# Kernel tuning notes

Hardware: AMD Instinct MI355X
Metric: run time of the kernel (lower is better)

Reference implementation:

```python
"""One inference step of a hybrid streaming encoder trunk (DEPTH layers, Hymba-style parallel head groups).

Per layer: x -> RMSNorm -> ONE combined input projection whose columns are partitioned into
  [c_q (Q_LORA) | c_kv (KV_LORA) | k_pe (QK_ROPE) | u (D_SSM)]
  * head group A: multi-head latent attention (DeepSeek-V3 style): q = RMSNorm(c_q) @ w_q_up -> 8 heads of
    (64 no-rope + 32 rotary) dims; latent = RMSNorm(c_kv) decompressed by w_kv_up into per-head k_nope / v;
    decoupled rotary key k_rope shared by all heads; block-causal chunk mask (CHUNK = 64 frames).
  * head group B: S5 diagonal complex state space: 32 channel groups of 16 channels, each driving one
    64-dim complex diagonal state (zero-order hold, per-group step), associative scan over positions,
    y = Re(C h) + D u, then GELU and a sigmoid GLU.
  group outputs are RMS-normalised, concatenated (512 + 512) and mapped by ONE output projection; residual add;
  then RMSNorm -> squared-ReLU MLP (4 * D_MODEL) -> residual add. One final RMSNorm after the trunk.

Inputs:
  x_prompt (BATCH, SEQ, D_MODEL)            first SEQ frames of BATCH new streams, positions 0..SEQ-1
  x_sample (DEC_BATCH, DEC_SEQ, D_MODEL)    next frames of DEC_BATCH running streams, positions PAST_LEN..
  cache_kv_latent (DEPTH, DEC_BATCH, PAST_LEN, KV_LORA)   normalised compressed KV latent of past frames
  cache_k_rope    (DEPTH, DEC_BATCH, PAST_LEN, QK_ROPE)   rotated decoupled key of past frames
  state_ssm_re, state_ssm_im (DEPTH, DEC_BATCH, N_SSM_GROUPS, SSM_STATE)  S5 state after the past frames
  weights with a leading DEPTH axis (g_final has none).
Returns (y_prompt (BATCH, SEQ, D_MODEL), y_sample (DEC_BATCH, DEC_SEQ, D_MODEL),
  new_kv_latent_prompt (DEPTH, BATCH, SEQ, KV_LORA), new_k_rope_prompt (DEPTH, BATCH, SEQ, QK_ROPE),
  new_ssm_re_prompt, new_ssm_im_prompt (DEPTH, BATCH, N_SSM_GROUPS, SSM_STATE),
  new_kv_latent_sample (DEPTH, DEC_BATCH, DEC_SEQ, KV_LORA), new_k_rope_sample (DEPTH, DEC_BATCH, DEC_SEQ, QK_ROPE),
  new_ssm_re_sample, new_ssm_im_sample (DEPTH, DEC_BATCH, N_SSM_GROUPS, SSM_STATE))
"""
import math
import jax
import jax.numpy as jnp
from jax import lax

D_MODEL = 1024
BATCH = 8
SEQ = 8192
DEPTH = 1
DEC_BATCH = 32
DEC_SEQ = 64
PAST_LEN = 4096

CHUNK = 64
Q_BLOCK = 128
D_MIX = D_MODEL
D_ATTN = D_MIX // 2
D_SSM = D_MIX - D_ATTN
N_HEADS = 8
QK_NOPE = 64
QK_ROPE = 32
V_DIM = D_ATTN // N_HEADS
KV_LORA = 256
Q_LORA = 768
ROPE_THETA = 10000.0
SSM_GROUP = 16
N_SSM_GROUPS = D_SSM // SSM_GROUP
SSM_STATE = 64
D_FF = 4 * D_MODEL
D_IN = Q_LORA + KV_LORA + QK_ROPE + D_SSM
SPLITS = (Q_LORA, Q_LORA + KV_LORA, Q_LORA + KV_LORA + QK_ROPE)
SOFTMAX_SCALE = (QK_NOPE + QK_ROPE) ** -0.5
EPS = 1e-6
NEG_INF = -1e30


def rmsnorm(x, g):
    xf = x.astype(jnp.float32)
    y = xf * lax.rsqrt(jnp.mean(xf * xf, axis=-1, keepdims=True) + EPS)
    return (y * g.astype(jnp.float32)).astype(x.dtype)


def apply_rope(x, pos):
    rdim = x.shape[-1]
    half = rdim // 2
    inv_freq = ROPE_THETA ** (-(jnp.arange(half, dtype=jnp.float32) * 2.0) / rdim)
    ang = pos.astype(jnp.float32)[:, None] * inv_freq[None, :]
    cos = jnp.cos(ang)[None, :, None, :]
    sin = jnp.sin(ang)[None, :, None, :]
    xf = x.astype(jnp.float32)
    x1, x2 = xf[..., :half], xf[..., half:]
    return jnp.concatenate([x1 * cos - x2 * sin, x1 * sin + x2 * cos], axis=-1).astype(x.dtype)


def chunk_attention(q, k, v, q_pos, k_pos):
    s = jnp.einsum("bqhd,bkhd->bhqk", q, k, preferred_element_type=jnp.float32) * SOFTMAX_SCALE
    visible = (k_pos[None, :] // CHUNK) <= (q_pos[:, None] // CHUNK)
    s = jnp.where(visible[None, None], s, NEG_INF)
    p = jax.nn.softmax(s, axis=-1)
    return jnp.einsum("bhqk,bkhd->bqhd", p.astype(v.dtype), v)


def mla_attention(q, k, v, q_pos, k_pos):
    bsz, t = q.shape[0], q.shape[1]
    if t <= Q_BLOCK:
        return chunk_attention(q, k, v, q_pos, k_pos)
    nb = t // Q_BLOCK
    qb = q.reshape(bsz, nb, Q_BLOCK, N_HEADS, q.shape[-1]).transpose(1, 0, 2, 3, 4)
    pb = q_pos.reshape(nb, Q_BLOCK)
    ob = lax.map(lambda args: chunk_attention(args[0], k, v, args[1], k_pos), (qb, pb))
    return ob.transpose(1, 0, 2, 3, 4).reshape(bsz, t, N_HEADS, V_DIM)


def s5_discretize(a_re, a_im, log_step):
    dt = jnp.exp(log_step.astype(jnp.float32))[:, None]
    lr, li = a_re.astype(jnp.float32), a_im.astype(jnp.float32)
    mag = jnp.exp(lr * dt)
    lb_re, lb_im = mag * jnp.cos(li * dt), mag * jnp.sin(li * dt)
    nr, ni = lb_re - 1.0, lb_im
    den = lr * lr + li * li
    coef_re = (nr * lr + ni * li) / den
    coef_im = (ni * lr - nr * li) / den
    return lb_re, lb_im, coef_re, coef_im


def _ssm_combine(e1, e2):
    a1r, a1i, b1r, b1i = e1
    a2r, a2i, b2r, b2i = e2
    return (a1r * a2r - a1i * a2i,
            a1r * a2i + a1i * a2r,
            a2r * b1r - a2i * b1i + b2r,
            a2r * b1i + a2i * b1r + b2i)


def s5_mixer(u, h0_re, h0_im, a_re, a_im, log_step, b_re, b_im, c_re, c_im, d_skip, w_glu):
    bsz, t, _ = u.shape
    f32 = jnp.float32
    lb_re, lb_im, coef_re, coef_im = s5_discretize(a_re, a_im, log_step)
    uf = u.astype(f32).reshape(bsz, t, N_SSM_GROUPS, SSM_GROUP)
    bu_re = jnp.einsum("btgp,gnp->btgn", uf, b_re.astype(f32))
    bu_im = jnp.einsum("btgp,gnp->btgn", uf, b_im.astype(f32))
    x_re = coef_re * bu_re - coef_im * bu_im
    x_im = coef_re * bu_im + coef_im * bu_re
    h0r, h0i = h0_re.astype(f32), h0_im.astype(f32)
    x_re = x_re.at[:, 0].add(lb_re * h0r - lb_im * h0i)
    x_im = x_im.at[:, 0].add(lb_re * h0i + lb_im * h0r)
    shape = (1, t, N_SSM_GROUPS, SSM_STATE)
    a_r = jnp.broadcast_to(lb_re, shape)
    a_i = jnp.broadcast_to(lb_im, shape)
    _, _, h_re, h_im = lax.associative_scan(_ssm_combine, (a_r, a_i, x_re, x_im), axis=1)
    y = (jnp.einsum("btgn,gpn->btgp", h_re, c_re.astype(f32))
         - jnp.einsum("btgn,gpn->btgp", h_im, c_im.astype(f32))
         + d_skip.astype(f32).reshape(N_SSM_GROUPS, SSM_GROUP) * uf)
    y = jax.nn.gelu(y.reshape(bsz, t, D_SSM))
    y = y * jax.nn.sigmoid(y @ w_glu.astype(f32))
    return y.astype(u.dtype), h_re[:, -1].astype(h0_re.dtype), h_im[:, -1].astype(h0_im.dtype)


def hybrid_layer(x, pos, past_latent, past_k_rope, past_pos, h0_re, h0_im,
                 g_mix, w_in, g_q_a, w_q_up, g_kv_a, w_kv_up, a_re, a_im, log_step,
                 b_re, b_im, c_re, c_im, d_skip, w_glu, g_attn_out, g_ssm_out, w_out,
                 g_mlp, w_up, w_down):
    bsz, t, _ = x.shape
    xn = rmsnorm(x, g_mix)
    c_q, c_kv, k_pe, u = jnp.split(xn @ w_in, SPLITS, axis=-1)
    q = (rmsnorm(c_q, g_q_a) @ w_q_up).reshape(bsz, t, N_HEADS, QK_NOPE + QK_ROPE)
    q = jnp.concatenate([q[..., :QK_NOPE], apply_rope(q[..., QK_NOPE:], pos)], axis=-1)
    latent = rmsnorm(c_kv, g_kv_a)
    k_rope = apply_rope(k_pe[:, :, None, :], pos)[:, :, 0, :]
    if past_latent is None:
        all_latent, all_k_rope, k_pos = latent, k_rope, pos
    else:
        all_latent = jnp.concatenate([past_latent, latent], axis=1)
        all_k_rope = jnp.concatenate([past_k_rope, k_rope], axis=1)
        k_pos = jnp.concatenate([past_pos, pos], axis=0)
    tk = all_latent.shape[1]
    kv = (all_latent @ w_kv_up).reshape(bsz, tk, N_HEADS, QK_NOPE + V_DIM)
    k = jnp.concatenate(
        [kv[..., :QK_NOPE], jnp.broadcast_to(all_k_rope[:, :, None, :], (bsz, tk, N_HEADS, QK_ROPE))],
        axis=-1)
    v = kv[..., QK_NOPE:]
    attn = mla_attention(q, k, v, pos, k_pos).reshape(bsz, t, D_ATTN)
    ssm, h_re, h_im = s5_mixer(u, h0_re, h0_im, a_re, a_im, log_step,
                               b_re, b_im, c_re, c_im, d_skip, w_glu)
    mixed = jnp.concatenate([rmsnorm(attn, g_attn_out), rmsnorm(ssm, g_ssm_out)], axis=-1) @ w_out
    h = x + mixed
    hn = rmsnorm(h, g_mlp)
    h = h + jnp.square(jax.nn.relu(hn @ w_up)) @ w_down
    return h, latent, k_rope, h_re, h_im


def setup_inputs(seed: int = 0) -> dict:
    key = jax.random.key(seed)
    ks = jax.random.split(key, 32)
    f32 = jnp.float32
    nrm = lambda k, shape, scale: jax.random.normal(k, shape, f32) * scale
    gain = lambda k, shape: 1.0 + 0.01 * jax.random.normal(k, shape, f32)
    L, G, N, P = DEPTH, N_SSM_GROUPS, SSM_STATE, SSM_GROUP
    n_idx = jnp.arange(N, dtype=f32)
    a_re = -0.5 + 0.01 * jax.random.normal(ks[6], (L, G, N), f32)
    a_im = math.pi * n_idx[None, None, :] + 0.01 * jax.random.normal(ks[7], (L, G, N), f32)
    log_step = jax.random.uniform(ks[8], (L, G), f32, math.log(1e-3), math.log(1e-1))
    return {
        "x_prompt": nrm(ks[0], (BATCH, SEQ, D_MODEL), 1.0),
        "x_sample": nrm(ks[1], (DEC_BATCH, DEC_SEQ, D_MODEL), 1.0),
        "cache_kv_latent": nrm(ks[2], (L, DEC_BATCH, PAST_LEN, KV_LORA), 1.0),
        "cache_k_rope": nrm(ks[3], (L, DEC_BATCH, PAST_LEN, QK_ROPE), 1.0),
        "state_ssm_re": nrm(ks[4], (L, DEC_BATCH, G, N), 0.5),
        "state_ssm_im": nrm(ks[5], (L, DEC_BATCH, G, N), 0.5),
        "g_mix": gain(ks[9], (L, D_MODEL)),
        "w_in": nrm(ks[10], (L, D_MODEL, D_IN), D_MODEL ** -0.5),
        "g_q_a": gain(ks[11], (L, Q_LORA)),
        "w_q_up": nrm(ks[12], (L, Q_LORA, N_HEADS * (QK_NOPE + QK_ROPE)), Q_LORA ** -0.5),
        "g_kv_a": gain(ks[13], (L, KV_LORA)),
        "w_kv_up": nrm(ks[14], (L, KV_LORA, N_HEADS * (QK_NOPE + V_DIM)), KV_LORA ** -0.5),
        "a_re": a_re,
        "a_im": a_im,
        "log_step": log_step,
        "b_re": nrm(ks[15], (L, G, N, P), (2 * P) ** -0.5),
        "b_im": nrm(ks[16], (L, G, N, P), (2 * P) ** -0.5),
        "c_re": nrm(ks[17], (L, G, P, N), N ** -0.5),
        "c_im": nrm(ks[18], (L, G, P, N), N ** -0.5),
        "d_skip": nrm(ks[19], (L, D_SSM), 1.0),
        "w_glu": nrm(ks[20], (L, D_SSM, D_SSM), D_SSM ** -0.5),
        "g_attn_out": gain(ks[21], (L, D_ATTN)),
        "g_ssm_out": gain(ks[22], (L, D_SSM)),
        "w_out": nrm(ks[23], (L, D_MIX, D_MODEL), D_MIX ** -0.5),
        "g_mlp": gain(ks[24], (L, D_MODEL)),
        "w_up": nrm(ks[25], (L, D_MODEL, D_FF), D_MODEL ** -0.5),
        "w_down": nrm(ks[26], (L, D_FF, D_MODEL), D_FF ** -0.5),
        "g_final": gain(ks[27], (D_MODEL,)),
    }


def reference(x_prompt, x_sample, cache_kv_latent, cache_k_rope, state_ssm_re, state_ssm_im,
              g_mix, w_in, g_q_a, w_q_up, g_kv_a, w_kv_up, a_re, a_im, log_step,
              b_re, b_im, c_re, c_im, d_skip, w_glu, g_attn_out, g_ssm_out, w_out,
              g_mlp, w_up, w_down, g_final):
    layer_weights = (g_mix, w_in, g_q_a, w_q_up, g_kv_a, w_kv_up, a_re, a_im, log_step,
                     b_re, b_im, c_re, c_im, d_skip, w_glu, g_attn_out, g_ssm_out, w_out,
                     g_mlp, w_up, w_down)

    def trunk(x, pos, past_latent, past_k_rope, past_pos, h0_re, h0_im):
        lat_out, kr_out, hr_out, hi_out = [], [], [], []
        for layer in range(DEPTH):
            w_l = [w[layer] for w in layer_weights]
            x, lat, kr, hr, hi = hybrid_layer(
                x, pos,
                None if past_latent is None else past_latent[layer],
                None if past_k_rope is None else past_k_rope[layer],
                past_pos, h0_re[layer], h0_im[layer], *w_l)
            lat_out.append(lat)
            kr_out.append(kr)
            hr_out.append(hr)
            hi_out.append(hi)
        return (rmsnorm(x, g_final), jnp.stack(lat_out), jnp.stack(kr_out),
                jnp.stack(hr_out), jnp.stack(hi_out))

    bp, tp = x_prompt.shape[0], x_prompt.shape[1]
    pos_p = jnp.arange(tp, dtype=jnp.int32)
    h0p = jnp.zeros((DEPTH, bp, N_SSM_GROUPS, SSM_STATE), state_ssm_re.dtype)
    y_prompt, lat_p, kr_p, hr_p, hi_p = trunk(x_prompt, pos_p, None, None, None, h0p, h0p)

    past = cache_kv_latent.shape[2]
    ts = x_sample.shape[1]
    past_pos = jnp.arange(past, dtype=jnp.int32)
    pos_s = past + jnp.arange(ts, dtype=jnp.int32)
    y_sample, lat_s, kr_s, hr_s, hi_s = trunk(x_sample, pos_s, cache_kv_latent, cache_k_rope,
                                              past_pos, state_ssm_re, state_ssm_im)
    return (y_prompt, y_sample, lat_p, kr_p, hr_p, hi_p, lat_s, kr_s, hr_s, hi_s)
```

## Files before the change

### kernel.hip

```cpp
#include <hip/hip_runtime.h>
#include <hip/hip_cooperative_groups.h>
#include <stdint.h>
#include <cstdio>
namespace cg = cooperative_groups;
#define DI __device__ __forceinline__

typedef unsigned short bf16_t;
typedef short bf16x8 __attribute__((ext_vector_type(8)));
typedef float f32x16 __attribute__((ext_vector_type(16)));
typedef float f32x4 __attribute__((ext_vector_type(4)));
typedef unsigned u32x4 __attribute__((ext_vector_type(4)));
typedef unsigned u32x2 __attribute__((ext_vector_type(2)));

constexpr int NTP = 65536, NTS = 2048, NT = NTP + NTS, NK = NTP + 32 * 4160;
constexpr int SKS = 4160;
constexpr size_t OFF_Y = 0;
constexpr size_t OFF_LATP = (size_t)NT * 1024;
constexpr size_t OFF_KRP = OFF_LATP + (size_t)NTP * 256;
constexpr size_t OFF_HRP = OFF_KRP + (size_t)NTP * 32;
constexpr size_t OFF_HIP = OFF_HRP + 8 * 32 * 64;
constexpr size_t OFF_LATS = OFF_HIP + 8 * 32 * 64;
constexpr size_t OFF_KRS = OFF_LATS + (size_t)NTS * 256;
constexpr size_t OFF_HRS = OFF_KRS + (size_t)NTS * 32;
constexpr size_t OFF_HIS = OFF_HRS + 32 * 32 * 64;
constexpr size_t VT_S_OFF = (size_t)8 * 512 * 8192;
constexpr float EPS = 1e-6f;
constexpr int LDS_BYTES = 66560;
constexpr int NPHASE = 10;
constexpr int AQT = 1, NQQ = 128 / (4 / (64 / (32 * AQT)));

struct Params {
  const float* in[28];
  float* out;
  bf16_t *WinT, *WqT, *WkT, *WvT, *WgT, *WoT, *WuT, *WdT, *BbT, *CcT;
  float2 *lam, *lam64, *rope;
  float *rstd_x, *cq_part, *ckv_part, *attn_part, *ssm_part, *h_part, *out_part;
  int* counters;
  float2 *E, *S;
  bf16_t *Kn, *Vt, *Q, *latb, *krb, *ub, *ssm_y, *mix, *xb, *cq, *hb, *act;
  float* ckv_raw;
  int ph_lo, ph_hi;
};

DI int tid() { int t = __builtin_amdgcn_workitem_id_x(); asm volatile("" : "+v"(t)); return t; }
DI unsigned pk_bf16(float lo, float hi) { unsigned r; asm("v_cvt_pk_bf16_f32 %0, %1, %2" : "=v"(r) : "v"(lo), "v"(hi)); return r; }
DI bf16_t f2bf(float x) { return (bf16_t)(pk_bf16(x, 0.f) & 0xffffu); }
DI float bf2f(bf16_t v) { return __uint_as_float(((unsigned)v) << 16); }
DI int crow(int i, int hh) { return (i & 3) + 8 * (i >> 2) + 4 * hh; }
DI const float* xrow(const Params& p, int row) { return row < NTP ? p.in[0] + (size_t)row * 1024 : p.in[1] + (size_t)(row - NTP) * 1024; }
DI int pos_of(int row) { return row < NTP ? (row & 8191) : 4096 + ((row - NTP) & 63); }
DI int kr_of(int row) { return row < NTP ? row : NTP + ((row - NTP) >> 6) * SKS + 4096 + ((row - NTP) & 63); }
#define MFMA32(a, b, c) __builtin_amdgcn_mfma_f32_32x32x16_bf16((a), (b), (c), 0, 0, 0)
#define MFMA16(a, b, c) __builtin_amdgcn_mfma_f32_16x16x32_bf16((a), (b), (c), 0, 0, 0)

DI void sincos_d(double x, double& s4, double& c4) {
  double k = rint(x * 0.15915494309189535);
  double rr = fma(-k, 6.283185307179586, x);
  rr = fma(-k, 2.4492935982947064e-16, rr);
  double y = rr * 0.25, y2 = y * y;
  double s = y * (1 - y2 / 6 * (1 - y2 / 20 * (1 - y2 / 42 * (1 - y2 / 72 * (1 - y2 / 110 * (1 - y2 / 156 * (1 - y2 / 210)))))));
  double c = 1 - y2 / 2 * (1 - y2 / 12 * (1 - y2 / 30 * (1 - y2 / 56 * (1 - y2 / 90 * (1 - y2 / 132 * (1 - y2 / 182))))));
  double s2 = 2 * s * c, c2 = 1 - 2 * s * s;
  s4 = 2 * s2 * c2; c4 = 1 - 2 * s2 * s2;
}

DI void gemm_core(const bf16_t* __restrict__ A, int lda, const bf16_t* __restrict__ B, int ldb, int nk,
                  int m0, int n0, char* lds, f32x16 (&acc)[2][2], int midk, const float* ratio) {
  const int t = tid(), lane = t & 63, wid = t >> 6, wm = wid >> 1, wn = wid & 1;
  const int r = lane & 31, hh = lane >> 5;
  const int lc = t & 7, lr = t >> 3;
  const unsigned woff = lr * 128 + ((lc ^ ((lr >> 1) & 7)) << 4);
  const bf16_t* ga = A + (size_t)(m0 + lr) * lda + lc * 8;
  const bf16_t* gb = B + (size_t)(n0 + lr) * ldb + lc * 8;
  char* sA = lds; char* sB = lds + 32768;
  u32x4 ra[4], rb[4];
#pragma unroll
  for (int i = 0; i < 4; ++i) { ra[i] = *(const u32x4*)(ga + (size_t)(32 * i) * lda); rb[i] = *(const u32x4*)(gb + (size_t)(32 * i) * ldb); }
#pragma unroll
  for (int i = 0; i < 4; ++i) { *(u32x4*)(sA + woff + i * 4096) = ra[i]; *(u32x4*)(sB + woff + i * 4096) = rb[i]; }
#pragma unroll
  for (int a = 0; a < 2; ++a)
#pragma unroll
    for (int b = 0; b < 2; ++b)
#pragma unroll
      for (int i = 0; i < 16; ++i) acc[a][b][i] = 0.f;
  __syncthreads();
  const int rsw = (r >> 1) & 7;
  const unsigned aoff = (wm * 64 + r) * 128, boff = (wn * 64 + r) * 128;
  for (int kt = 0; kt < nk; ++kt) {
    const int cur = kt & 1;
    const bool more = (kt + 1 < nk);
    if (more) {
      const bf16_t* ga2 = ga + (kt + 1) * 64; const bf16_t* gb2 = gb + (kt + 1) * 64;
#pragma unroll
      for (int i = 0; i < 4; ++i) { ra[i] = *(const u32x4*)(ga2 + (size_t)(32 * i) * lda); rb[i] = *(const u32x4*)(gb2 + (size_t)(32 * i) * ldb); }
    }
    if (midk && kt == midk) {
#pragma unroll
      for (int mt = 0; mt < 2; ++mt)
#pragma unroll
        for (int i = 0; i < 16; ++i) { const float f = ratio[wm * 64 + mt * 32 + crow(i, hh)]; acc[mt][0][i] *= f; acc[mt][1][i] *= f; }
    }
    const char* cA = sA + cur * 16384; const char* cB = sB + cur * 16384;
#pragma unroll
    for (int ks = 0; ks < 4; ++ks) {
      const unsigned co = (((ks * 2 + hh) ^ rsw) << 4);
      const bf16x8 a0 = *(const bf16x8*)(cA + aoff + co), a1 = *(const bf16x8*)(cA + aoff + 4096 + co);
      const bf16x8 b0 = *(const bf16x8*)(cB + boff + co), b1 = *(const bf16x8*)(cB + boff + 4096 + co);
      acc[0][0] = MFMA32(a0, b0, acc[0][0]); acc[0][1] = MFMA32(a0, b1, acc[0][1]);
      acc[1][0] = MFMA32(a1, b0, acc[1][0]); acc[1][1] = MFMA32(a1, b1, acc[1][1]);
    }
    if (more) {
      char* nA = sA + (cur ^ 1) * 16384; char* nB = sB + (cur ^ 1) * 16384;
#pragma unroll
      for (int i = 0; i < 4; ++i) { *(u32x4*)(nA + woff + i * 4096) = ra[i]; *(u32x4*)(nB + woff + i * 4096) = rb[i]; }
    }
    __syncthreads();
  }
}

DI void rowscale_load(float* rs, const float* src, int np, float inv_dim, int m0) {
  const int t = tid();
  if (t < 128) {
    const int row = m0 + t;
    if (np == 0) rs[t] = src[row];
    else { float s = 0.f; for (int j = 0; j < np; ++j) s += src[(size_t)row * np + j]; rs[t] = rsqrtf(s * inv_dim + EPS); }
  }
}
DI float half_reduce(float s) {
  s += __shfl_xor(s, 1); s += __shfl_xor(s, 2); s += __shfl_xor(s, 4); s += __shfl_xor(s, 8); s += __shfl_xor(s, 16); return s;
}

#define EPI_IDS int t = tid(); asm volatile("" : "+v"(t)); const int lane = t & 63, wid = t >> 6, wm = wid >> 1, wn = wid & 1, r = lane & 31, hh = lane >> 5; (void)lane; (void)wid; (void)wm; (void)wn; (void)r; (void)hh;
#define GEMM_IDS const int t = tid(), lane = t & 63, wid = t >> 6, wm = wid >> 1, wn = wid & 1, r = lane & 31, hh = lane >> 5; (void)t; (void)wm; (void)wn; (void)r; (void)hh;

DI void transpose_tile(const float* __restrict__ src, int ld, int K, int kt, int nt, int job, const float* g0, const float* g1, bf16_t* __restrict__ dst, char* lds) {
  bf16_t* tile = (bf16_t*)lds;
  const int t = tid(), nl = t & 63, kq = t >> 6;
  const int n = nt * 64 + nl;
  int c = n;
  if (job == 0) { c = n < 1024 ? n : (n < 1536 ? 1056 + (n - 1024) : (n < 1568 ? 1024 + (n - 1536) : -1)); }
  else if (job == 2) c = (n >> 6) * 128 + (n & 63);
  else if (job == 3) c = (n >> 6) * 128 + 64 + (n & 63);
#pragma unroll 4
  for (int pass = 0; pass < 16; ++pass) {
    const int kl = pass * 4 + kq, k = kt * 64 + kl;
    float v = 0.f;
    if (c >= 0) {
      v = src[(size_t)k * ld + c];
      if (g0) { const float g = (g1 && k >= 512) ? g1[k - 512] : g0[k]; v *= g; }
    }
    tile[nl * 66 + kl] = f2bf(v);
  }
  __syncthreads();
  const int kl = t & 63;
#pragma unroll 4
  for (int pass = 0; pass < 16; ++pass) { const int nl2 = pass * 4 + kq; dst[(size_t)(nt * 64 + nl2) * K + kt * 64 + kl] = tile[nl2 * 66 + kl]; }
  __syncthreads();
}

DI void phase0(const Params& p, char* lds) {
  const int t = tid(), nb = gridDim.x, bid = blockIdx.x, lane = t & 63, wid = t >> 6;
  if (bid == 0 && t < 64) p.counters[t] = 0;
  for (int ti = bid; ti < 2992; ti += nb) {
    int job, base, nNt, ld, K; const float* src; const float* g0 = nullptr; const float* g1 = nullptr; bf16_t* dst;
    if (ti < 416) { job = 0; base = 0; nNt = 26; ld = 1568; K = 1024; src = p.in[7]; g0 = p.in[6]; dst = p.WinT; }
    else if (ti < 560) { job = 1; base = 416; nNt = 12; ld = 768; K = 768; src = p.in[9]; g0 = p.in[8]; dst = p.WqT; }
    else if (ti < 592) { job = 2; base = 560; nNt = 8; ld = 1024; K = 256; src = p.in[11]; dst = p.WkT; }
    else if (ti < 624) { job = 3; base = 592; nNt = 8; ld = 1024; K = 256; src = p.in[11]; dst = p.WvT; }
    else if (ti < 688) { job = 4; base = 624; nNt = 8; ld = 512; K = 512; src = p.in[20]; dst = p.WgT; }
    else if (ti < 944) { job = 5; base = 688; nNt = 16; ld = 1024; K = 1024; src = p.in[23]; g0 = p.in[21]; g1 = p.in[22]; dst = p.WoT; }
    else if (ti < 1968) { job = 6; base = 944; nNt = 64; ld = 4096; K = 1024; src = p.in[25]; g0 = p.in[24]; dst = p.WuT; }
    else { job = 7; base = 1968; nNt = 16; ld = 1024; K = 4096; src = p.in[26]; dst = p.WdT; }
    const int tile = ti - base;
    transpose_tile(src, ld, K, tile / nNt, tile % nNt, job, g0, g1, dst, lds);
  }
  for (int row = bid * 4 + wid; row < NT; row += nb * 4) {
    const float* x = xrow(p, row);
    f32x4 v[4]; float ss = 0.f;
#pragma unroll
    for (int j = 0; j < 4; ++j) { v[j] = *(const f32x4*)(x + lane * 4 + 256 * j); ss += v[j][0] * v[j][0] + v[j][1] * v[j][1] + v[j][2] * v[j][2] + v[j][3] * v[j][3]; }
    ss += __shfl_xor(ss, 32); ss = half_reduce(ss);
#pragma unroll
    for (int j = 0; j < 4; ++j) { u32x2 w; w.x = pk_bf16(v[j][0], v[j][1]); w.y = pk_bf16(v[j][2], v[j][3]); *(u32x2*)(p.xb + (size_t)row * 1024 + lane * 4 + 256 * j) = w; }
    if (lane == 0) p.rstd_x[row] = rsqrtf(ss * (1.f / 1024.f) + EPS);
  }
  const int gt = bid * 256 + t, ngt = nb * 256;
  for (int v = gt; v < 32 * 4096 * 32; v += ngt) {
    const size_t e0 = (size_t)v * 8; const int b = (int)(e0 >> 20), rem = (int)(e0 & 1048575), tt = rem >> 8, c = rem & 255;
    const f32x4 a = *(const f32x4*)(p.in[2] + e0), bq = *(const f32x4*)(p.in[2] + e0 + 4);
    u32x4 w; w.x = pk_bf16(a[0], a[1]); w.y = pk_bf16(a[2], a[3]); w.z = pk_bf16(bq[0], bq[1]); w.w = pk_bf16(bq[2], bq[3]);
    *(u32x4*)(p.latb + (size_t)(NTP + b * SKS + tt) * 256 + c) = w;
  }
  for (int v = gt; v < 32 * 4096 * 4; v += ngt) {
    const size_t e0 = (size_t)v * 8; const int b = (int)(e0 >> 17), rem = (int)(e0 & 131071), tt = rem >> 5, c = rem & 31;
    const f32x4 a = *(const f32x4*)(p.in[3] + e0), bq = *(const f32x4*)(p.in[3] + e0 + 4);
    u32x4 w; w.x = pk_bf16(a[0], a[1]); w.y = pk_bf16(a[2], a[3]); w.z = pk_bf16(bq[0], bq[1]); w.w = pk_bf16(bq[2], bq[3]);
    *(u32x4*)(p.krb + (size_t)(NTP + b * SKS + tt) * 32 + c) = w;
  }
  if (gt < 2048) {
    const int g = gt >> 6, n = gt & 63;
    const double dt = exp((double)p.in[14][g]);
    const double lr = p.in[12][gt], li = p.in[13][gt];
    const double mag = exp(lr * dt); double s, c; sincos_d(li * dt, s, c);
    const double lbr = mag * c, lbi = mag * s;
    const double nr = lbr - 1.0, ni = lbi, den = lr * lr + li * li;
    const double cr = (nr * lr + ni * li) / den, ci = (ni * lr - nr * li) / den;
    p.lam[gt] = make_float2((float)lbr, (float)lbi);
    const double mag64 = exp(64.0 * lr * dt); sincos_d(64.0 * li * dt, s, c);
    p.lam64[gt] = make_float2((float)(mag64 * c), (float)(mag64 * s));
    for (int q = 0; q < 16; ++q) {
      const double br = p.in[15][(size_t)gt * 16 + q], bi = p.in[16][(size_t)gt * 16 + q];
      p.BbT[(size_t)(g * 128 + n) * 16 + q] = f2bf((float)(cr * br - ci * bi));
      p.BbT[(size_t)(g * 128 + 64 + n) * 16 + q] = f2bf((float)(cr * bi + ci * br));
      p.CcT[(size_t)(g * 16 + q) * 128 + n] = f2bf(p.in[17][(size_t)(g * 16 + q) * 64 + n]);
      p.CcT[(size_t)(g * 16 + q) * 128 + 64 + n] = f2bf(-p.in[18][(size_t)(g * 16 + q) * 64 + n]);
    }
  }
  for (int e = gt; e < 8192 * 16; e += ngt) {
    const int pos = e >> 4, i = e & 15;
    const float inv = (float)exp(-(double)i * (9.210340371976184 / 16.0));
    const float ang = (float)pos * inv;
    double s, c; sincos_d((double)ang, s, c);
    p.rope[e] = make_float2((float)c, (float)s);
  }
}

DI void phase1(const Params& p, char* lds) {
  float* rs = (float*)(lds + 65536);
  const int ntiles = 528 * 13;
  for (int ti = blockIdx.x; ti < ntiles; ti += gridDim.x) {
    const int tm = ti / 13, tn = ti % 13, m0 = tm * 128, n0 = tn * 128;
    __syncthreads();
    rowscale_load(rs, p.rstd_x, 0, 0.f, m0);
    f32x16 acc[2][2];
    gemm_core(p.xb, 1024, p.WinT, 1024, 16, m0, n0, lds, acc, 0, nullptr);
    { EPI_IDS
    if (tn < 8) {
#pragma unroll
      for (int mt = 0; mt < 2; ++mt)
#pragma unroll
        for (int i = 0; i < 16; ++i) {
          const int rl = wm * 64 + mt * 32 + crow(i, hh), row = m0 + rl;
          const float sc = rs[rl];
          const float v0 = acc[mt][0][i] * sc, v1 = acc[mt][1][i] * sc;
          const int c0 = n0 + wn * 64 + r;
          if (tn < 6) { bf16_t* d = p.cq + (size_t)row * 768 + c0; d[0] = f2bf(v0); d[32] = f2bf(v1); }
          else { float* d = p.ckv_raw + (size_t)row * 256 + (c0 - 768); d[0] = v0; d[32] = v1; }
          const float s = half_reduce(v0 * v0 + v1 * v1);
          if (r == 0) { if (tn < 6) p.cq_part[(size_t)row * 12 + tn * 2 + wn] = s; else p.ckv_part[(size_t)row * 4 + (tn - 6) * 2 + wn] = s; }
        }
    } else if (tn < 12) {
#pragma unroll
      for (int mt = 0; mt < 2; ++mt)
#pragma unroll
        for (int i = 0; i < 16; ++i) {
          const int rl = wm * 64 + mt * 32 + crow(i, hh), row = m0 + rl;
          const float sc = rs[rl];
          bf16_t* d = p.ub + (size_t)row * 512 + (n0 - 1024) + wn * 64 + r;
          d[0] = f2bf(acc[mt][0][i] * sc); d[32] = f2bf(acc[mt][1][i] * sc);
        }
    } else if (wn == 0) {
#pragma unroll
      for (int mt = 0; mt < 2; ++mt)
#pragma unroll
        for (int i = 0; i < 16; ++i) {
          const int rl = wm * 64 + mt * 32 + crow(i, hh), row = m0 + rl;
          const float v0 = acc[mt][0][i] * rs[rl];
          const float other = __shfl_xor(v0, 16);
          const float2 cs = p.rope[pos_of(row) * 16 + (r & 15)];
          const float o = (r < 16) ? (v0 * cs.x - other * cs.y) : (other * cs.y + v0 * cs.x);
          float* dst = row < NTP ? p.out + OFF_KRP + (size_t)row * 32 : p.out + OFF_KRS + (size_t)(row - NTP) * 32;
          dst[r] = o;
          p.krb[(size_t)kr_of(row) * 32 + r] = f2bf(o);
        }
    }
    }
  }
}

DI void ssm_chunk(const Params& p, int row0, int g, float& hr, float& hi, bool write_y, char* lds_w) {
  const int lane = tid() & 63, r = lane & 31, hh = lane >> 5;
  const float2 lm = p.lam[g * 64 + lane];
  bf16x8 bfr[4];
#pragma unroll
  for (int nt = 0; nt < 4; ++nt) bfr[nt] = *(const bf16x8*)(p.BbT + (size_t)(g * 128 + nt * 32 + r) * 16 + hh * 8);
  const int fr = lane & 15, fq = lane >> 4;
  bf16x8 cfr[4];
#pragma unroll
  for (int ks = 0; ks < 4; ++ks) cfr[ks] = *(const bf16x8*)(p.CcT + (size_t)(g * 16 + fr) * 128 + ks * 32 + fq * 8);
  const float dsk = p.in[19][g * 16 + fr];
#pragma unroll 1
  for (int sub = 0; sub < 2; ++sub) {
    const int rb = row0 + sub * 32;
    const bf16x8 uf = *(const bf16x8*)(p.ub + (size_t)(rb + r) * 512 + g * 16 + hh * 8);
    f32x16 z; for (int i = 0; i < 16; ++i) z[i] = 0.f;
    const f32x16 x0 = MFMA32(uf, bfr[0], z), x1 = MFMA32(uf, bfr[1], z), x2 = MFMA32(uf, bfr[2], z), x3 = MFMA32(uf, bfr[3], z);
    float xr0[16], xr1[16], xi0[16], xi1[16];
#pragma unroll
    for (int i = 0; i < 16; ++i) {
      const float sre = hh ? x0[i] : x1[i];
      const float rre = __shfl_xor(sre, 32);
      const float sim = hh ? x2[i] : x3[i];
      const float rim = __shfl_xor(sim, 32);
      xr0[i] = hh ? rre : x0[i]; xr1[i] = hh ? x1[i] : rre;
      xi0[i] = hh ? rim : x2[i]; xi1[i] = hh ? x3[i] : rim;
    }
    bf16_t* Hs = (bf16_t*)lds_w;
#pragma unroll
    for (int m = 0; m < 4; ++m) {
#pragma unroll
      for (int half = 0; half < 2; ++half) {
#pragma unroll
        for (int jj = 0; jj < 4; ++jj) {
          const int i = 4 * m + jj, tt = 8 * m + 4 * half + jj;
          const float xr = half ? xr1[i] : xr0[i], xi = half ? xi1[i] : xi0[i];
          const float nr = lm.x * hr - lm.y * hi + xr;
          const float ni = lm.x * hi + lm.y * hr + xi;
          hr = nr; hi = ni;
          if (write_y) { Hs[tt * 136 + lane] = f2bf(hr); Hs[tt * 136 + 64 + lane] = f2bf(hi); }
        }
      }
    }
    if (write_y) {
      asm volatile("s_waitcnt lgkmcnt(0)" ::: "memory");
      __builtin_amdgcn_wave_barrier();
#pragma unroll
      for (int mt = 0; mt < 2; ++mt) {
        f32x4 y = {0.f, 0.f, 0.f, 0.f};
#pragma unroll
        for (int ks = 0; ks < 4; ++ks) {
          const bf16x8 hf = *(const bf16x8*)(Hs + (mt * 16 + fr) * 136 + ks * 32 + fq * 8);
          y = MFMA16(hf, cfr[ks], y);
        }
#pragma unroll
        for (int j = 0; j < 4; ++j) {
          const int row = rb + mt * 16 + fq * 4 + j;
          const float u = bf2f(p.ub[(size_t)row * 512 + g * 16 + fr]);
          const float v = y[j] + dsk * u;
          const float zz = 0.7978845608028654f * (v + 0.044715f * v * v * v);
          const float th = 1.f - 2.f / (__expf(2.f * zz) + 1.f);
          p.ssm_y[(size_t)row * 512 + g * 16 + fr] = f2bf(0.5f * v * (1.f + th));
        }
      }
      asm volatile("s_waitcnt lgkmcnt(0)" ::: "memory");
      __builtin_amdgcn_wave_barrier();
    }
  }
}

DI void phase2(const Params& p, char* lds) {
  const int lane = tid() & 63, wid = tid() >> 6;
  const int nb = gridDim.x, bid = blockIdx.x;
  for (int row = bid * 4 + wid; row < NT; row += nb * 4) {
    const f32x4 v = *(const f32x4*)(p.ckv_raw + (size_t)row * 256 + lane * 4);
    const f32x4 pp = *(const f32x4*)(p.ckv_part + (size_t)row * 4);
    const float rstd = rsqrtf((pp[0] + pp[1] + pp[2] + pp[3]) * (1.f / 256.f) + EPS);
    const f32x4 g = *(const f32x4*)(p.in[10] + lane * 4);
    f32x4 o; o[0] = v[0] * rstd * g[0]; o[1] = v[1] * rstd * g[1]; o[2] = v[2] * rstd * g[2]; o[3] = v[3] * rstd * g[3];
    float* dst = row < NTP ? p.out + OFF_LATP + (size_t)row * 256 : p.out + OFF_LATS + (size_t)(row - NTP) * 256;
    *(f32x4*)(dst + lane * 4) = o;
    u32x2 w; w.x = pk_bf16(o[0], o[1]); w.y = pk_bf16(o[2], o[3]);
    *(u32x2*)(p.latb + (size_t)kr_of(row) * 256 + lane * 4) = w;
  }
  for (int it = bid * 4 + wid; it < 8 * 128 * 32; it += nb * 4) {
    const int g = it & 31, c = (it >> 5) & 127, b = it >> 12;
    float hr = 0.f, hi = 0.f;
    ssm_chunk(p, b * 8192 + c * 64, g, hr, hi, false, lds + wid * 8704);
    p.E[(size_t)it * 64 + lane] = make_float2(hr, hi);
  }
  float* rs = (float*)(lds + 65536);
  for (int ti = bid; ti < 528 * 6; ti += nb) {
    const int tm = ti / 6, tn = ti % 6, m0 = tm * 128, n0 = tn * 128;
    __syncthreads();
    rowscale_load(rs, p.cq_part, 12, 1.f / 768.f, m0);
    f32x16 acc[2][2];
    gemm_core(p.cq, 768, p.WqT, 768, 12, m0, n0, lds, acc, 0, nullptr);
    int t2 = tid(); asm volatile("" : "+v"(t2)); const int lane2 = t2 & 63, wid2 = t2 >> 6, wm = wid2 >> 1, wn = wid2 & 1, r = lane2 & 31, hh = lane2 >> 5;
    const float qs = 0.10206207261596577f * 1.4426950408889634f;
#pragma unroll
    for (int mt = 0; mt < 2; ++mt)
#pragma unroll
      for (int nt = 0; nt < 2; ++nt) {
        const int cb = n0 + wn * 64 + nt * 32;
        const bool isrope = (cb % 96) == 64;
#pragma unroll
        for (int i = 0; i < 16; ++i) {
          const int rl = wm * 64 + mt * 32 + crow(i, hh), row = m0 + rl;
          float v = acc[mt][nt][i] * rs[rl];
          if (isrope) {
            const float other = __shfl_xor(v, 16);
            const float2 cs = p.rope[pos_of(row) * 16 + (r & 15)];
            v = (r < 16) ? (v * cs.x - other * cs.y) : (other * cs.y + v * cs.x);
          }
          p.Q[(size_t)row * 768 + cb + r] = f2bf(v * qs);
        }
      }
  }
}

DI void phase3(const Params& p, char* lds) {
  const int lane = tid() & 63, wid = tid() >> 6;
  const int nb = gridDim.x, bid = blockIdx.x;
  for (int it = bid * 4 + wid; it < 256; it += nb * 4) {
    const int b = it >> 5, g = it & 31;
    const float2 l64 = p.lam64[g * 64 + lane];
    float sr = 0.f, si = 0.f;
    for (int c = 0; c < 128; ++c) {
      const size_t idx = ((size_t)((b * 128 + c) * 32 + g)) * 64 + lane;
      p.S[idx] = make_float2(sr, si);
      const float2 e = p.E[idx];
      const float nr = l64.x * sr - l64.y * si + e.x, ni = l64.x * si + l64.y * sr + e.y;
      sr = nr; si = ni;
    }
  }
  for (int ti = bid; ti < 1552 * 4; ti += nb) {
    const int tm = ti >> 2, tn = ti & 3, m0 = tm * 128, n0 = tn * 128;
    f32x16 acc[2][2];
    gemm_core(p.latb, 256, p.WkT, 256, 4, m0, n0, lds, acc, 0, nullptr);
    int t2 = tid(); asm volatile("" : "+v"(t2)); const int lane2 = t2 & 63, wid2 = t2 >> 6, wm = wid2 >> 1, wn = wid2 & 1, r = lane2 & 31, hh = lane2 >> 5;
#pragma unroll
    for (int mt = 0; mt < 2; ++mt)
#pragma unroll
      for (int nt = 0; nt < 2; ++nt)
#pragma unroll
        for (int i = 0; i < 16; ++i) {
          const int row = m0 + wm * 64 + mt * 32 + crow(i, hh);
          p.Kn[(size_t)row * 512 + n0 + wn * 64 + nt * 32 + r] = f2bf(acc[mt][nt][i]);
        }
  }
  for (int ti = bid; ti < 1552 * 4; ti += nb) {
    const int tn = ti >> 2, tm = ti & 3, m0 = tm * 128, n0 = tn * 128;
    f32x16 acc[2][2];
    gemm_core(p.WvT, 256, p.latb, 256, 4, m0, n0, lds, acc, 0, nullptr);
    int t2 = tid(); asm volatile("" : "+v"(t2)); const int lane2 = t2 & 63, wid2 = t2 >> 6, wm = wid2 >> 1, wn = wid2 & 1, r = lane2 & 31, hh = lane2 >> 5;
#pragma unroll
    for (int nt = 0; nt < 2; ++nt) {
      const int kr = n0 + wn * 64 + nt * 32 + r;
      size_t cbase; int S;
      if (kr < NTP) { cbase = (size_t)(kr >> 13) * 512 * 8192 + (kr & 8191); S = 8192; }
      else { const int k2 = kr - NTP, b = k2 / SKS, tt = k2 - b * SKS; cbase = VT_S_OFF + (size_t)b * 512 * SKS + tt; S = SKS; }
#pragma unroll
      for (int mt = 0; mt < 2; ++mt)
#pragma unroll
        for (int i = 0; i < 16; ++i) {
          const int hd = m0 + wm * 64 + mt * 32 + crow(i, hh);
          p.Vt[cbase + (size_t)hd * S] = f2bf(acc[mt][nt][i]);
        }
    }
  }
}

template <int QT>
DI void attn_item(const Params& p, int kind, int b, int h, int qq, char* lds) {
  const int t = tid(), lane = t & 63, wid = t >> 6, r = lane & 31, hh = lane >> 5;
  int qrow0, nkb_w, nkb_max, S; size_t kr0; const bf16_t* vt_base;
  constexpr int RW = 32 * QT, WPC = 64 / RW, CPB = 4 / WPC;
  if (kind == 0) {
    const int c = qq * CPB + wid / WPC; qrow0 = b * 8192 + c * 64 + (wid % WPC) * RW; nkb_w = c + 1; nkb_max = qq * CPB + CPB; kr0 = (size_t)b * 8192; S = 8192;
    vt_base = p.Vt + (size_t)(b * 8 + h) * 64 * 8192;
  } else {
    qrow0 = NTP + b * 64 + (wid % WPC) * RW; nkb_w = (wid < WPC) ? 65 : 0; nkb_max = 65; kr0 = (size_t)NTP + (size_t)b * SKS; S = SKS;
    vt_base = p.Vt + VT_S_OFF + (size_t)(b * 8 + h) * 64 * SKS;
  }
  bf16x8 qf[QT][6];
#pragma unroll
  for (int qt = 0; qt < QT; ++qt)
#pragma unroll
    for (int ks = 0; ks < 6; ++ks) qf[qt][ks] = *(const bf16x8*)(p.Q + (size_t)(qrow0 + qt * 32 + r) * 768 + h * 96 + ks * 16 + hh * 8);
  f32x16 o[2][QT];
  float mrun[QT], lrun[QT];
#pragma unroll
  for (int qt = 0; qt < QT; ++qt) { mrun[qt] = -1e30f; lrun[qt] = 0.f;
#pragma unroll
    for (int dt = 0; dt < 2; ++dt)
#pragma unroll
      for (int i = 0; i < 16; ++i) o[dt][qt][i] = 0.f; }
  const int kkey = t >> 3, kc = t & 7;
  const int rkey = t >> 2, rc = t & 3;
  const int vd = t >> 3, vc = t & 7;
  const bf16_t* gk = p.Kn + (kr0 + kkey) * 512 + h * 64 + kc * 8;
  const bf16_t* gr = p.krb + (kr0 + rkey) * 32 + rc * 8;
  const bf16_t* gv = vt_base + (size_t)vd * S + vc * 8;
  const unsigned kw0 = kkey * 208 + kc * 16, kw1 = kw0 + 32 * 208, rw = rkey * 208 + 128 + rc * 16;
  const unsigned vlo = vd * 144 + (vc >> 1) * 32 + (vc & 1) * 8, vhi = vlo + 16;
  constexpr int KB = 13312, VB = 9216, BUF = KB + VB;
  u32x4 k0r, k1r, rr, v0r, v1r;
  k0r = *(const u32x4*)gk; k1r = *(const u32x4*)(gk + 32 * 512); rr = *(const u32x4*)gr;
  v0r = *(const u32x4*)gv; v1r = *(const u32x4*)(gv + (size_t)32 * S);
  __syncthreads();
  {
    char* kb_ = lds; char* vb_ = lds + KB;
    *(u32x4*)(kb_ + kw0) = k0r; *(u32x4*)(kb_ + kw1) = k1r; *(u32x4*)(kb_ + rw) = rr;
    *(u32x2*)(vb_ + vlo) = (u32x2){v0r.x, v0r.y}; *(u32x2*)(vb_ + vhi) = (u32x2){v0r.z, v0r.w};
    *(u32x2*)(vb_ + vlo + 32 * 144) = (u32x2){v1r.x, v1r.y}; *(u32x2*)(vb_ + vhi + 32 * 144) = (u32x2){v1r.z, v1r.w};
  }
  __syncthreads();
  for (int kb = 0; kb < nkb_max; ++kb) {
    const int cur = kb & 1;
    const bool more = kb + 1 < nkb_max;
    if (more) {
      const size_t ko = (size_t)(kb + 1) * 64;
      k0r = *(const u32x4*)(gk + ko * 512); k1r = *(const u32x4*)(gk + (ko + 32) * 512); rr = *(const u32x4*)(gr + ko * 32);
      v0r = *(const u32x4*)(gv + ko); v1r = *(const u32x4*)(gv + (size_t)32 * S + ko);
    }
    if (kb < nkb_w) {
      const char* kt_ = lds + cur * BUF; const char* vt_ = kt_ + KB;
      f32x16 st[2][QT];
#pragma unroll
      for (int kt = 0; kt < 2; ++kt)
#pragma unroll
        for (int qt = 0; qt < QT; ++qt)
#pragma unroll
          for (int i = 0; i < 16; ++i) st[kt][qt][i] = 0.f;
#pragma unroll
      for (int ks = 0; ks < 6; ++ks)
#pragma unroll
        for (int kt = 0; kt < 2; ++kt) {
          const bf16x8 kf = *(const bf16x8*)(kt_ + (kt * 32 + r) * 208 + ks * 32 + hh * 16);
#pragma unroll
          for (int qt = 0; qt < QT; ++qt) st[kt][qt] = MFMA32(kf, qf[qt][ks], st[kt][qt]);
        }
      bf16x8 pb[2][QT][2];
#pragma unroll
      for (int qt = 0; qt < QT; ++qt) {
        float mx = mrun[qt];
#pragma unroll
        for (int kt = 0; kt < 2; ++kt)
#pragma unroll
          for (int i = 0; i < 16; ++i) mx = fmaxf(mx, st[kt][qt][i]);
        mx = fmaxf(mx, __shfl_xor(mx, 32));
        const float alpha = __builtin_amdgcn_exp2f(mrun[qt] - mx);
        mrun[qt] = mx;
        float ls = 0.f;
#pragma unroll
        for (int kt = 0; kt < 2; ++kt) {
#pragma unroll
          for (int i = 0; i < 16; ++i) { const float pv = __builtin_amdgcn_exp2f(st[kt][qt][i] - mx); ls += pv; st[kt][qt][i] = pv; }
#pragma unroll
          for (int s2 = 0; s2 < 2; ++s2) {
            u32x4 w;
            w.x = pk_bf16(st[kt][qt][8 * s2 + 0], st[kt][qt][8 * s2 + 1]); w.y = pk_bf16(st[kt][qt][8 * s2 + 2], st[kt][qt][8 * s2 + 3]);
            w.z = pk_bf16(st[kt][qt][8 * s2 + 4], st[kt][qt][8 * s2 + 5]); w.w = pk_bf16(st[kt][qt][8 * s2 + 6], st[kt][qt][8 * s2 + 7]);
            pb[kt][qt][s2] = __builtin_bit_cast(bf16x8, w);
          }
        }
        lrun[qt] = lrun[qt] * alpha + ls;
#pragma unroll
        for (int dt = 0; dt < 2; ++dt)
#pragma unroll
          for (int i = 0; i < 16; ++i) o[dt][qt][i] *= alpha;
      }
#pragma unroll
      for (int dt = 0; dt < 2; ++dt)
#pragma unroll
        for (int kt = 0; kt < 2; ++kt)
#pragma unroll
          for (int s2 = 0; s2 < 2; ++s2) {
            const bf16x8 vf = *(const bf16x8*)(vt_ + (dt * 32 + r) * 144 + (kt * 2 + s2) * 32 + hh * 16);
#pragma unroll
            for (int qt = 0; qt < QT; ++qt) o[dt][qt] = MFMA32(vf, pb[kt][qt][s2], o[dt][qt]);
          }
    }
    if (more) {
      char* kb_ = lds + (cur ^ 1) * BUF; char* vb_ = kb_ + KB;
      *(u32x4*)(kb_ + kw0) = k0r; *(u32x4*)(kb_ + kw1) = k1r; *(u32x4*)(kb_ + rw) = rr;
      *(u32x2*)(vb_ + vlo) = (u32x2){v0r.x, v0r.y}; *(u32x2*)(vb_ + vhi) = (u32x2){v0r.z, v0r.w};
      *(u32x2*)(vb_ + vlo + 32 * 144) = (u32x2){v1r.x, v1r.y}; *(u32x2*)(vb_ + vhi + 32 * 144) = (u32x2){v1r.z, v1r.w};
    }
    __syncthreads();
  }
  if (nkb_w > 0) {
#pragma unroll
    for (int qt = 0; qt < QT; ++qt) {
      const float lt = lrun[qt] + __shfl_xor(lrun[qt], 32);
      const float inv = 1.f / lt;
      const int row = qrow0 + qt * 32 + r;
      float ss = 0.f;
#pragma unroll
      for (int dt = 0; dt < 2; ++dt)
#pragma unroll
        for (int i4 = 0; i4 < 4; ++i4) {
          const float a0 = o[dt][qt][4 * i4] * inv, a1 = o[dt][qt][4 * i4 + 1] * inv, a2 = o[dt][qt][4 * i4 + 2] * inv, a3 = o[dt][qt][4 * i4 + 3] * inv;
          ss += a0 * a0 + a1 * a1 + a2 * a2 + a3 * a3;
          u32x2 w; w.x = pk_bf16(a0, a1); w.y = pk_bf16(a2, a3);
          *(u32x2*)(p.mix + (size_t)row * 1024 + h * 64 + dt * 32 + 8 * i4 + 4 * hh) = w;
        }
      ss += __shfl_xor(ss, 32);
      if (hh == 0) p.attn_part[(size_t)row * 8 + h] = ss;
    }
  }
}

DI void phase4(const Params& p, char* lds) {
  const int t = tid(), lane = t & 63, wid = t >> 6;
  const int nb = gridDim.x, bid = blockIdx.x;
  int* nxt = (int*)(lds + 65536);
  for (;;) {
    __syncthreads();
    if (t == 0) *nxt = atomicAdd(p.counters, 1);
    __syncthreads();
    const int it = *nxt;
    if (it >= 256 + 64 * NQQ) break;
    if (it < 256) attn_item<AQT>(p, 1, it >> 3, it & 7, 0, lds);
    else { const int j = it - 256; const int qq = NQQ - 1 - (j >> 6), bh = j & 63; attn_item<AQT>(p, 0, bh >> 3, bh & 7, qq, lds); }
  }
  __syncthreads();
  for (int it = bid * 4 + wid; it < 8 * 128 * 32 + 1024; it += nb * 4) {
    if (it < 8 * 128 * 32) {
      const int g = it & 31, c = (it >> 5) & 127, b = it >> 12;
      const float2 s0 = p.S[(size_t)it * 64 + lane];
      float hr = s0.x, hi = s0.y;
      ssm_chunk(p, b * 8192 + c * 64, g, hr, hi, true, lds + wid * 8704);
      if (c == 127) { p.out[OFF_HRP + (size_t)(b * 32 + g) * 64 + lane] = hr; p.out[OFF_HIP + (size_t)(b * 32 + g) * 64 + lane] = hi; }
    } else {
      const int j = it - 8 * 128 * 32, g = j & 31, b = j >> 5;
      float hr = p.in[4][(size_t)(b * 32 + g) * 64 + lane], hi = p.in[5][(size_t)(b * 32 + g) * 64 + lane];
      ssm_chunk(p, NTP + b * 64, g, hr, hi, true, lds + wid * 8704);
      p.out[OFF_HRS + (size_t)(b * 32 + g) * 64 + lane] = hr; p.out[OFF_HIS + (size_t)(b * 32 + g) * 64 + lane] = hi;
    }
  }
}

DI void phase5(const Params& p, char* lds) {
  for (int ti = blockIdx.x; ti < 528 * 4; ti += gridDim.x) {
    const int tm = ti >> 2, tn = ti & 3, m0 = tm * 128, n0 = tn * 128;
    f32x16 acc[2][2];
    gemm_core(p.ssm_y, 512, p.WgT, 512, 8, m0, n0, lds, acc, 0, nullptr);
    { EPI_IDS
#pragma unroll
    for (int mt = 0; mt < 2; ++mt)
#pragma unroll
      for (int i = 0; i < 16; ++i) {
        const int row = m0 + wm * 64 + mt * 32 + crow(i, hh);
        float ss = 0.f;
#pragma unroll
        for (int nt = 0; nt < 2; ++nt) {
          const int col = n0 + wn * 64 + nt * 32 + r;
          const float y = bf2f(p.ssm_y[(size_t)row * 512 + col]);
          const float o = y / (1.f + __expf(-acc[mt][nt][i]));
          ss += o * o;
          p.mix[(size_t)row * 1024 + 512 + col] = f2bf(o);
        }
        ss = half_reduce(ss);
        if (r == 0) p.ssm_part[(size_t)row * 8 + tn * 2 + wn] = ss;
      }
    }
  }
}

DI void phase6(const Params& p, char* lds) {
  float* rsS = (float*)(lds + 65536); float* ratio = rsS + 128;
  for (int ti = blockIdx.x; ti < 528 * 8; ti += gridDim.x) {
    const int tm = ti >> 3, tn = ti & 7, m0 = tm * 128, n0 = tn * 128;
    __syncthreads();
    if (tid() < 128) {
      const int t = tid(); const int row = m0 + t; float sa = 0.f, sb = 0.f;
      for (int j = 0; j < 8; ++j) { sa += p.attn_part[(size_t)row * 8 + j]; sb += p.ssm_part[(size_t)row * 8 + j]; }
      const float ra = rsqrtf(sa * (1.f / 512.f) + EPS), rb = rsqrtf(sb * (1.f / 512.f) + EPS);
      rsS[t] = rb; ratio[t] = ra / rb;
    }
    f32x16 acc[2][2];
    gemm_core(p.mix, 1024, p.WoT, 1024, 16, m0, n0, lds, acc, 8, ratio);
    { EPI_IDS
#pragma unroll
    for (int mt = 0; mt < 2; ++mt)
#pragma unroll
      for (int i = 0; i < 16; ++i) {
        const int rl = wm * 64 + mt * 32 + crow(i, hh), row = m0 + rl;
        const float sc = rsS[rl];
        const float* xr = xrow(p, row);
        float ss = 0.f;
#pragma unroll
        for (int nt = 0; nt < 2; ++nt) {
          const int col = n0 + wn * 64 + nt * 32 + r;
          const float hv = xr[col] + acc[mt][nt][i] * sc;
          ss += hv * hv;
          p.out[OFF_Y + (size_t)row * 1024 + col] = hv;
          p.hb[(size_t)row * 1024 + col] = f2bf(hv);
        }
        ss = half_reduce(ss);
        if (r == 0) p.h_part[(size_t)row * 16 + tn * 2 + wn] = ss;
      }
    }
  }
}

DI void phase7(const Params& p, char* lds) {
  float* rs = (float*)(lds + 65536);
  for (int ti = blockIdx.x; ti < 528 * 32; ti += gridDim.x) {
    const int tm = ti >> 5, tn = ti & 31, m0 = tm * 128, n0 = tn * 128;
    __syncthreads();
    rowscale_load(rs, p.h_part, 16, 1.f / 1024.f, m0);
    f32x16 acc[2][2];
    gemm_core(p.hb, 1024, p.WuT, 1024, 16, m0, n0, lds, acc, 0, nullptr);
    { EPI_IDS
#pragma unroll
    for (int mt = 0; mt < 2; ++mt)
#pragma unroll
      for (int i = 0; i < 16; ++i) {
        const int rl = wm * 64 + mt * 32 + crow(i, hh), row = m0 + rl;
        const float sc = rs[rl];
#pragma unroll
        for (int nt = 0; nt < 2; ++nt) {
          const float v = fmaxf(acc[mt][nt][i] * sc, 0.f);
          p.act[(size_t)row * 4096 + n0 + wn * 64 + nt * 32 + r] = f2bf(v * v);
        }
      }
    }
  }
}

DI void phase8(const Params& p, char* lds) {
  for (int ti = blockIdx.x; ti < 528 * 8; ti += gridDim.x) {
    const int tm = ti >> 3, tn = ti & 7, m0 = tm * 128, n0 = tn * 128;
    f32x16 acc[2][2];
    gemm_core(p.act, 4096, p.WdT, 4096, 64, m0, n0, lds, acc, 0, nullptr);
    { EPI_IDS
#pragma unroll
    for (int mt = 0; mt < 2; ++mt)
#pragma unroll
      for (int i = 0; i < 16; ++i) {
        const int row = m0 + wm * 64 + mt * 32 + crow(i, hh);
        float ss = 0.f;
#pragma unroll
        for (int nt = 0; nt < 2; ++nt) {
          const size_t idx = OFF_Y + (size_t)row * 1024 + n0 + wn * 64 + nt * 32 + r;
          const float ov = p.out[idx] + acc[mt][nt][i];
          ss += ov * ov;
          p.out[idx] = ov;
        }
        ss = half_reduce(ss);
        if (r == 0) p.out_part[(size_t)row * 16 + tn * 2 + wn] = ss;
      }
    }
  }
}

DI void phase9(const Params& p) {
  const int t = tid(), lane = t & 63, wid = t >> 6;
  for (int row = blockIdx.x * 4 + wid; row < NT; row += gridDim.x * 4) {
    float s = 0.f;
    for (int j = 0; j < 16; ++j) s += p.out_part[(size_t)row * 16 + j];
    const float rstd = rsqrtf(s * (1.f / 1024.f) + EPS);
    float* y = p.out + OFF_Y + (size_t)row * 1024;
#pragma unroll
    for (int j = 0; j < 4; ++j) {
      f32x4 v = *(const f32x4*)(y + lane * 4 + 256 * j);
      const f32x4 g = *(const f32x4*)(p.in[27] + lane * 4 + 256 * j);
      v[0] *= rstd * g[0]; v[1] *= rstd * g[1]; v[2] *= rstd * g[2]; v[3] *= rstd * g[3];
      *(f32x4*)(y + lane * 4 + 256 * j) = v;
    }
  }
}

template <bool COOP>
__global__ void __launch_bounds__(256, 2) mega(Params p) {
  __shared__ __attribute__((aligned(16))) char lds[LDS_BYTES];
  for (int ph = p.ph_lo; ph < p.ph_hi; ++ph) {
#ifdef ONLY_PHASE
    if (ph != ONLY_PHASE) continue;
#endif
    switch (ph) {
      case 0: phase0(p, lds); break;
      case 1: phase1(p, lds); break;
      case 2: phase2(p, lds); break;
      case 3: phase3(p, lds); break;
      case 4: phase4(p, lds); break;
      case 5: phase5(p, lds); break;
      case 6: phase6(p, lds); break;
      case 7: phase7(p, lds); break;
      case 8: phase8(p, lds); break;
      default: phase9(p); break;
    }
    if (COOP) { if (ph + 1 < p.ph_hi) cg::this_grid().sync(); }
  }
}

static size_t al256(size_t x) { return (x + 255) & ~(size_t)255; }

extern "C" void kernel_launch(void* const* d_in, const int* in_sizes, int n_in, void* d_out, int out_size, void* d_ws, size_t ws_size, hipStream_t stream) {
  Params p{};
  for (int i = 0; i < 28; ++i) p.in[i] = (const float*)d_in[i];
  p.out = (float*)d_out;
  char* base = (char*)d_ws; size_t off = 0;
  auto take = [&](size_t bytes) { char* q = base + off; off = al256(off + bytes); return q; };
  p.WinT = (bf16_t*)take((size_t)1664 * 1024 * 2);
  p.WqT = (bf16_t*)take((size_t)768 * 768 * 2);
  p.WkT = (bf16_t*)take((size_t)512 * 256 * 2);
  p.WvT = (bf16_t*)take((size_t)512 * 256 * 2);
  p.WgT = (bf16_t*)take((size_t)512 * 512 * 2);
  p.WoT = (bf16_t*)take((size_t)1024 * 1024 * 2);
  p.WuT = (bf16_t*)take((size_t)4096 * 1024 * 2);
  p.WdT = (bf16_t*)take((size_t)1024 * 4096 * 2);
  p.BbT = (bf16_t*)take((size_t)32 * 128 * 16 * 2);
  p.CcT = (bf16_t*)take((size_t)32 * 16 * 128 * 2);
  p.lam = (float2*)take(2048 * 8);
  p.lam64 = (float2*)take(2048 * 8);
  p.rope = (float2*)take((size_t)8192 * 16 * 8);
  p.rstd_x = (float*)take((size_t)NT * 4);
  p.cq_part = (float*)take((size_t)NT * 12 * 4);
  p.ckv_part = (float*)take((size_t)NT * 4 * 4);
  p.attn_part = (float*)take((size_t)NT * 8 * 4);
  p.ssm_part = (float*)take((size_t)NT * 8 * 4);
  p.h_part = (float*)take((size_t)NT * 16 * 4);
  p.out_part = (float*)take((size_t)NT * 16 * 4);
  p.counters = (int*)take(256);
  p.E = (float2*)take((size_t)8 * 128 * 32 * 64 * 8);
  p.S = (float2*)take((size_t)8 * 128 * 32 * 64 * 8);
  const size_t a0 = off;
  p.Kn = (bf16_t*)take((size_t)NK * 512 * 2);
  const size_t aVt = off;
  p.Vt = (bf16_t*)take((size_t)NK * 512 * 2);
  p.Q = (bf16_t*)take((size_t)NT * 768 * 2);
  p.latb = (bf16_t*)take((size_t)NK * 256 * 2);
  p.krb = (bf16_t*)take((size_t)NK * 32 * 2);
  p.ub = (bf16_t*)take((size_t)NT * 512 * 2);
  const size_t aSsmY = off;
  p.ssm_y = (bf16_t*)take((size_t)NT * 512 * 2);
  p.mix = (bf16_t*)take((size_t)NT * 1024 * 2);
  const size_t total = off;
  p.xb = (bf16_t*)(base + a0);
  p.cq = (bf16_t*)(base + aVt);
  p.ckv_raw = (float*)(base + aVt + al256((size_t)NT * 768 * 2));
  p.act = (bf16_t*)(base + a0);
  const size_t aHb = a0 + al256((size_t)NT * 4096 * 2);
  p.hb = (bf16_t*)(base + aHb);
  if (aHb + (size_t)NT * 1024 * 2 > aSsmY || total > ws_size) { fprintf(stderr, "workspace layout error: total %zu ws %zu\n", total, ws_size); return; }

  const int MULTI = 1;
  if (MULTI) {
    for (int ph = 0; ph < NPHASE; ++ph) {
      p.ph_lo = ph; p.ph_hi = ph + 1;
      hipLaunchKernelGGL(mega<false>, dim3(512), dim3(256), 0, stream, p);
    }
  } else {
    static int grid_blocks = 0;
    if (!grid_blocks) {
      int dev = 0, cus = 0, per_cu = 0;
      hipGetDevice(&dev);
      hipDeviceGetAttribute(&cus, hipDeviceAttributeMultiprocessorCount, dev);
      hipOccupancyMaxActiveBlocksPerMultiprocessor(&per_cu, mega<true>, 256, 0);
      grid_blocks = cus * per_cu;
    }
    p.ph_lo = 0; p.ph_hi = NPHASE;
    void* args[] = {&p};
    hipError_t e = hipLaunchCooperativeKernel((void*)mega<true>, dim3(grid_blocks), dim3(256), args, 0, stream);
    if (e != hipSuccess) fprintf(stderr, "cooperative launch failed: %s (grid %d)\n", hipGetErrorString(e), grid_blocks);
  }
}
```

Before: 5.208 ms.

## Stream GEMM tiles persistently, vectorize epilogues, and switch to a single cooperative launch

Adds a persistent gemm_stream helper that prefetches the next tile's operands and row scales during the last k-steps of the current tile, and uses it in the projection, MLP-up and MLP-down phases with grouped tile orders. The MFMA operand order is swapped so each lane holds four contiguous columns of a row, which lets epilogues write packed bf16x4 and float4 values. The activation buffer gets a blocked layout for the down projection. The host now issues a single cooperative launch with a custom atomic grid barrier in place of ten separate launches, and some double-precision exp calls are replaced by float expf. This removes launch gaps and tile-boundary stalls, but risks spin-barrier overhead and a small loss of precision in the SSM and rope tables.

After: 5.441 ms. 1.04x slower.

```diff
diff --git a/kernel.hip b/kernel.hip
--- a/kernel.hip
+++ b/kernel.hip
@@ -25,7 +25,7 @@
 constexpr size_t OFF_HIS = OFF_HRS + 32 * 32 * 64;
 constexpr size_t VT_S_OFF = (size_t)8 * 512 * 8192;
 constexpr float EPS = 1e-6f;
-constexpr int LDS_BYTES = 66560;
+constexpr int LDS_BYTES = 67584;
 constexpr int NPHASE = 10;
 constexpr int AQT = 1, NQQ = 128 / (4 / (64 / (32 * AQT)));
 
@@ -43,7 +43,9 @@
 };
 
 DI int tid() { int t = __builtin_amdgcn_workitem_id_x(); asm volatile("" : "+v"(t)); return t; }
-DI unsigned pk_bf16(float lo, float hi) { unsigned r; asm("v_cvt_pk_bf16_f32 %0, %1, %2" : "=v"(r) : "v"(lo), "v"(hi)); return r; }
+typedef __bf16 nbf16x2 __attribute__((ext_vector_type(2)));
+typedef float f32x2 __attribute__((ext_vector_type(2)));
+DI unsigned pk_bf16(float lo, float hi) { f32x2 v = {lo, hi}; return __builtin_bit_cast(unsigned, __builtin_convertvector(v, nbf16x2)); }
 DI bf16_t f2bf(float x) { return (bf16_t)(pk_bf16(x, 0.f) & 0xffffu); }
 DI float bf2f(bf16_t v) { return __uint_as_float(((unsigned)v) << 16); }
 DI int crow(int i, int hh) { return (i & 3) + 8 * (i >> 2) + 4 * hh; }
@@ -98,8 +100,9 @@
     if (midk && kt == midk) {
 #pragma unroll
       for (int mt = 0; mt < 2; ++mt)
-#pragma unroll
-        for (int i = 0; i < 16; ++i) { const float f = ratio[wm * 64 + mt * 32 + crow(i, hh)]; acc[mt][0][i] *= f; acc[mt][1][i] *= f; }
+      { const float f = ratio[wm * 64 + mt * 32 + r];
+#pragma unroll
+        for (int i = 0; i < 16; ++i) { acc[mt][0][i] *= f; acc[mt][1][i] *= f; } }
     }
     const char* cA = sA + cur * 16384; const char* cB = sB + cur * 16384;
 #pragma unroll
@@ -107,8 +110,8 @@
       const unsigned co = (((ks * 2 + hh) ^ rsw) << 4);
       const bf16x8 a0 = *(const bf16x8*)(cA + aoff + co), a1 = *(const bf16x8*)(cA + aoff + 4096 + co);
       const bf16x8 b0 = *(const bf16x8*)(cB + boff + co), b1 = *(const bf16x8*)(cB + boff + 4096 + co);
-      acc[0][0] = MFMA32(a0, b0, acc[0][0]); acc[0][1] = MFMA32(a0, b1, acc[0][1]);
-      acc[1][0] = MFMA32(a1, b0, acc[1][0]); acc[1][1] = MFMA32(a1, b1, acc[1][1]);
+      acc[0][0] = MFMA32(b0, a0, acc[0][0]); acc[0][1] = MFMA32(b1, a0, acc[0][1]);
+      acc[1][0] = MFMA32(b0, a1, acc[1][0]); acc[1][1] = MFMA32(b1, a1, acc[1][1]);
     }
     if (more) {
       char* nA = sA + (cur ^ 1) * 16384; char* nB = sB + (cur ^ 1) * 16384;
@@ -127,6 +130,81 @@
     else { float s = 0.f; for (int j = 0; j < np; ++j) s += src[(size_t)row * np + j]; rs[t] = rsqrtf(s * inv_dim + EPS); }
   }
 }
+
+template <bool BLKA = false, class TileFn, class RsFn, class EpiFn>
+DI void gemm_stream(const bf16_t* __restrict__ A, int lda, const bf16_t* __restrict__ B, int ldb, int nk, char* lds, int midk,
+                    TileFn tile_fn, RsFn rs_fn, EpiFn epi) {
+  int m0, n0;
+  if (!tile_fn(0, m0, n0)) return;
+  const int t = tid(), lane = t & 63, wid = t >> 6, wm = wid >> 1, wn = wid & 1;
+  const int r = lane & 31, hh = lane >> 5;
+  const int lc = t & 7, lr = t >> 3;
+  const unsigned woff = lr * 128 + ((lc ^ ((lr >> 1) & 7)) << 4);
+  char* sA = lds; char* sB = lds + 32768;
+  float* rsbuf = (float*)(lds + 65536);
+  const int rsw = (r >> 1) & 7;
+  const unsigned aoff = (wm * 64 + r) * 128, boff = (wn * 64 + r) * 128;
+  int lj = 0, lkt = 0, lm0 = m0, ln0 = n0; bool lvalid = true;
+  u32x4 ra0[4], rb0[4], ra1[4], rb1[4];
+#define GS_LOAD(RA, RB) do {   \
+        \
+      const bf16_t* ga_ = BLKA ? A + ((size_t)(lm0 >> 7) * nk + lkt) * 8192 + lr * 64 + lc * 8 : A + (size_t)(lm0 + lr) * lda + lc * 8 + lkt * 64; const bf16_t* gb_ = B + (size_t)(ln0 + lr) * ldb + lc * 8 + lkt * 64; \
+      _Pragma("unroll") for (int i = 0; i < 4; ++i) { RA[i] = *(const u32x4*)(ga_ + (size_t)(32 * i) * (BLKA ? 64 : lda)); RB[i] = *(const u32x4*)(gb_ + (size_t)(32 * i) * ldb); } \
+      if (++lkt == nk) { lkt = 0; if (lvalid) { ++lj; lvalid = tile_fn(lj, lm0, ln0); } } } while (0)
+  GS_LOAD(ra0, rb0);
+  GS_LOAD(ra1, rb1);
+  {
+    float2 rv = make_float2(0.f, 0.f);
+    if (t < 128) rv = rs_fn(m0, t);
+    __syncthreads();
+#pragma unroll
+    for (int i = 0; i < 4; ++i) { *(u32x4*)(sA + woff + i * 4096) = ra0[i]; *(u32x4*)(sB + woff + i * 4096) = rb0[i]; }
+    if (t < 128) { rsbuf[t] = rv.x; rsbuf[128 + t] = rv.y; }
+    __syncthreads();
+  }
+  int cur = 0;
+  for (int j = 0;; ++j) {
+    int m1 = 0, n1 = 0;
+    const bool has_next = tile_fn(j + 1, m1, n1);
+    const float* rs = rsbuf + (j & 1) * 256;
+    f32x16 acc[2][2];
+#pragma unroll
+    for (int a = 0; a < 2; ++a)
+#pragma unroll
+      for (int b = 0; b < 2; ++b)
+#pragma unroll
+        for (int i = 0; i < 16; ++i) acc[a][b][i] = 0.f;
+#define GS_STEP(RL_A, RL_B, RW_A, RW_B, KT) do { \
+      const bool last_ = ((KT) + 1 == nk); const bool wr_ = !last_ || has_next; \
+      float2 rv_ = make_float2(0.f, 0.f); \
+      if (last_ && has_next) { if (t < 128) rv_ = rs_fn(m1, t); asm volatile("" : "+v"(rv_.x), "+v"(rv_.y)); }   \
+      GS_LOAD(RL_A, RL_B); \
+      if (midk && (KT) == midk) { _Pragma("unroll") for (int mt = 0; mt < 2; ++mt) { const float f = rs[128 + wm * 64 + mt * 32 + r]; \
+          _Pragma("unroll") for (int i = 0; i < 16; ++i) { acc[mt][0][i] *= f; acc[mt][1][i] *= f; } } } \
+      const char* cA = sA + cur * 16384; const char* cB = sB + cur * 16384; \
+      _Pragma("unroll") for (int ks = 0; ks < 4; ++ks) { \
+        const unsigned co = (((ks * 2 + hh) ^ rsw) << 4); \
+        const bf16x8 a0 = *(const bf16x8*)(cA + aoff + co), a1 = *(const bf16x8*)(cA + aoff + 4096 + co); \
+        const bf16x8 b0 = *(const bf16x8*)(cB + boff + co), b1 = *(const bf16x8*)(cB + boff + 4096 + co); \
+        acc[0][0] = MFMA32(b0, a0, acc[0][0]); acc[0][1] = MFMA32(b1, a0, acc[0][1]); \
+        acc[1][0] = MFMA32(b0, a1, acc[1][0]); acc[1][1] = MFMA32(b1, a1, acc[1][1]); } \
+      if (wr_) { char* nA = sA + (cur ^ 1) * 16384; char* nB = sB + (cur ^ 1) * 16384; \
+        _Pragma("unroll") for (int i = 0; i < 4; ++i) { *(u32x4*)(nA + woff + i * 4096) = RW_A[i]; *(u32x4*)(nB + woff + i * 4096) = RW_B[i]; } \
+        if (last_ && t < 128) { float* rn = rsbuf + ((j + 1) & 1) * 256; rn[t] = rv_.x; rn[128 + t] = rv_.y; } } \
+      __syncthreads(); cur ^= 1; } while (0)
+    for (int kt = 0; kt < nk; kt += 2) {
+      GS_STEP(ra0, rb0, ra1, rb1, kt);
+      GS_STEP(ra1, rb1, ra0, rb0, kt + 1);
+    }
+    epi(acc, m0, n0, rs);
+    if (!has_next) break;
+    m0 = m1; n0 = n1;
+  }
+#undef GS_STEP
+#undef GS_LOAD
+  __syncthreads();
+}
+
 DI float half_reduce(float s) {
   s += __shfl_xor(s, 1); s += __shfl_xor(s, 2); s += __shfl_xor(s, 4); s += __shfl_xor(s, 8); s += __shfl_xor(s, 16); return s;
 }
@@ -161,7 +239,6 @@
 
 DI void phase0(const Params& p, char* lds) {
   const int t = tid(), nb = gridDim.x, bid = blockIdx.x, lane = t & 63, wid = t >> 6;
-  if (bid == 0 && t < 64) p.counters[t] = 0;
   for (int ti = bid; ti < 2992; ti += nb) {
     int job, base, nNt, ld, K; const float* src; const float* g0 = nullptr; const float* g1 = nullptr; bf16_t* dst;
     if (ti < 416) { job = 0; base = 0; nNt = 26; ld = 1568; K = 1024; src = p.in[7]; g0 = p.in[6]; dst = p.WinT; }
@@ -200,14 +277,14 @@
   }
   if (gt < 2048) {
     const int g = gt >> 6, n = gt & 63;
-    const double dt = exp((double)p.in[14][g]);
+    const double dt = (double)expf(p.in[14][g]);
     const double lr = p.in[12][gt], li = p.in[13][gt];
-    const double mag = exp(lr * dt); double s, c; sincos_d(li * dt, s, c);
+    const double mag = (double)expf((float)(lr * dt)); double s, c; sincos_d(li * dt, s, c);
     const double lbr = mag * c, lbi = mag * s;
     const double nr = lbr - 1.0, ni = lbi, den = lr * lr + li * li;
     const double cr = (nr * lr + ni * li) / den, ci = (ni * lr - nr * li) / den;
     p.lam[gt] = make_float2((float)lbr, (float)lbi);
-    const double mag64 = exp(64.0 * lr * dt); sincos_d(64.0 * li * dt, s, c);
+    const double mag64 = (double)expf((float)(64.0 * lr * dt)); sincos_d(64.0 * li * dt, s, c);
     p.lam64[gt] = make_float2((float)(mag64 * c), (float)(mag64 * s));
     for (int q = 0; q < 16; ++q) {
       const double br = p.in[15][(size_t)gt * 16 + q], bi = p.in[16][(size_t)gt * 16 + q];
@@ -219,7 +296,7 @@
   }
   for (int e = gt; e < 8192 * 16; e += ngt) {
     const int pos = e >> 4, i = e & 15;
-    const float inv = (float)exp(-(double)i * (9.210340371976184 / 16.0));
+    const float inv = expf(-(float)i * (9.210340371976184f / 16.0f));
     const float ang = (float)pos * inv;
     double s, c; sincos_d((double)ang, s, c);
     p.rope[e] = make_float2((float)c, (float)s);
@@ -229,53 +306,73 @@
 DI void phase1(const Params& p, char* lds) {
   float* rs = (float*)(lds + 65536);
   const int ntiles = 528 * 13;
-  for (int ti = blockIdx.x; ti < ntiles; ti += gridDim.x) {
-    const int tm = ti / 13, tn = ti % 13, m0 = tm * 128, n0 = tn * 128;
-    __syncthreads();
-    rowscale_load(rs, p.rstd_x, 0, 0.f, m0);
-    f32x16 acc[2][2];
-    gemm_core(p.xb, 1024, p.WinT, 1024, 16, m0, n0, lds, acc, 0, nullptr);
+  {
+    auto tile_fn = [&](int j, int& m0, int& n0) -> bool { const int li = (int)(blockIdx.x >> 3) + j * (int)(gridDim.x >> 3); const int ti_ = li / 13, tj_ = li - ti_ * 13; const int tbig = ti_ * 8 + (int)(blockIdx.x & 7); if (tbig >= 528) return false; m0 = tbig * 128; n0 = tj_ * 128; return true; };
+    auto rs_fn = [&](int m0, int t) -> float2 { return make_float2(p.rstd_x[m0 + t], 0.f); };
+    auto epi = [&](f32x16 (&acc)[2][2], int m0, int n0, const float* rs) {
+    const int tn = n0 >> 7; (void)tn;
     { EPI_IDS
     if (tn < 8) {
 #pragma unroll
-      for (int mt = 0; mt < 2; ++mt)
-#pragma unroll
-        for (int i = 0; i < 16; ++i) {
-          const int rl = wm * 64 + mt * 32 + crow(i, hh), row = m0 + rl;
-          const float sc = rs[rl];
-          const float v0 = acc[mt][0][i] * sc, v1 = acc[mt][1][i] * sc;
-          const int c0 = n0 + wn * 64 + r;
-          if (tn < 6) { bf16_t* d = p.cq + (size_t)row * 768 + c0; d[0] = f2bf(v0); d[32] = f2bf(v1); }
-          else { float* d = p.ckv_raw + (size_t)row * 256 + (c0 - 768); d[0] = v0; d[32] = v1; }
-          const float s = half_reduce(v0 * v0 + v1 * v1);
-          if (r == 0) { if (tn < 6) p.cq_part[(size_t)row * 12 + tn * 2 + wn] = s; else p.ckv_part[(size_t)row * 4 + (tn - 6) * 2 + wn] = s; }
-        }
+      for (int mt = 0; mt < 2; ++mt) {
+        const int rl = wm * 64 + mt * 32 + r, row = m0 + rl;
+        const float sc = rs[rl];
+        float ss = 0.f;
+#pragma unroll
+        for (int nt = 0; nt < 2; ++nt)
+#pragma unroll
+          for (int i4 = 0; i4 < 4; ++i4) {
+            const float v0 = acc[mt][nt][4 * i4] * sc, v1 = acc[mt][nt][4 * i4 + 1] * sc, v2 = acc[mt][nt][4 * i4 + 2] * sc, v3 = acc[mt][nt][4 * i4 + 3] * sc;
+            ss += v0 * v0 + v1 * v1 + v2 * v2 + v3 * v3;
+            const int col = n0 + wn * 64 + nt * 32 + 8 * i4 + 4 * hh;
+            if (tn < 6) { u32x2 w; w.x = pk_bf16(v0, v1); w.y = pk_bf16(v2, v3); *(u32x2*)(p.cq + (size_t)row * 768 + col) = w; }
+            else { f32x4 w = {v0, v1, v2, v3}; *(f32x4*)(p.ckv_raw + (size_t)row * 256 + (col - 768)) = w; }
+          }
+        ss += __shfl_xor(ss, 32);
+        if (hh == 0) { if (tn < 6) p.cq_part[(size_t)row * 12 + tn * 2 + wn] = ss; else p.ckv_part[(size_t)row * 4 + (tn - 6) * 2 + wn] = ss; }
+      }
     } else if (tn < 12) {
 #pragma unroll
-      for (int mt = 0; mt < 2; ++mt)
-#pragma unroll
-        for (int i = 0; i < 16; ++i) {
-          const int rl = wm * 64 + mt * 32 + crow(i, hh), row = m0 + rl;
-          const float sc = rs[rl];
-          bf16_t* d = p.ub + (size_t)row * 512 + (n0 - 1024) + wn * 64 + r;
-          d[0] = f2bf(acc[mt][0][i] * sc); d[32] = f2bf(acc[mt][1][i] * sc);
-        }
+      for (int mt = 0; mt < 2; ++mt) {
+        const int rl = wm * 64 + mt * 32 + r, row = m0 + rl;
+        const float sc = rs[rl];
+#pragma unroll
+        for (int nt = 0; nt < 2; ++nt)
+#pragma unroll
+          for (int i4 = 0; i4 < 4; ++i4) {
+            u32x2 w; w.x = pk_bf16(acc[mt][nt][4 * i4] * sc, acc[mt][nt][4 * i4 + 1] * sc); w.y = pk_bf16(acc[mt][nt][4 * i4 + 2] * sc, acc[mt][nt][4 * i4 + 3] * sc);
+            *(u32x2*)(p.ub + (size_t)row * 512 + (n0 - 1024) + wn * 64 + nt * 32 + 8 * i4 + 4 * hh) = w;
+          }
+      }
     } else if (wn == 0) {
 #pragma unroll
-      for (int mt = 0; mt < 2; ++mt)
-#pragma unroll
-        for (int i = 0; i < 16; ++i) {
-          const int rl = wm * 64 + mt * 32 + crow(i, hh), row = m0 + rl;
-          const float v0 = acc[mt][0][i] * rs[rl];
-          const float other = __shfl_xor(v0, 16);
-          const float2 cs = p.rope[pos_of(row) * 16 + (r & 15)];
-          const float o = (r < 16) ? (v0 * cs.x - other * cs.y) : (other * cs.y + v0 * cs.x);
-          float* dst = row < NTP ? p.out + OFF_KRP + (size_t)row * 32 : p.out + OFF_KRS + (size_t)(row - NTP) * 32;
-          dst[r] = o;
-          p.krb[(size_t)kr_of(row) * 32 + r] = f2bf(o);
-        }
-    }
-    }
+      for (int mt = 0; mt < 2; ++mt) {
+        const int rl = wm * 64 + mt * 32 + r, row = m0 + rl;
+        const float sc = rs[rl];
+        float* dst = row < NTP ? p.out + OFF_KRP + (size_t)row * 32 : p.out + OFF_KRS + (size_t)(row - NTP) * 32;
+        bf16_t* dkb = p.krb + (size_t)kr_of(row) * 32;
+        const float* rp = (const float*)(p.rope + pos_of(row) * 16);
+#pragma unroll
+        for (int ih = 0; ih < 2; ++ih) {
+          const int j0 = 8 * ih + 4 * hh;
+          const f32x4 c01 = *(const f32x4*)(rp + 2 * j0), c23 = *(const f32x4*)(rp + 2 * j0 + 4);
+          const float cc[4] = {c01[0], c01[2], c23[0], c23[2]}, sn[4] = {c01[1], c01[3], c23[1], c23[3]};
+          f32x4 o1, o2;
+#pragma unroll
+          for (int jj = 0; jj < 4; ++jj) {
+            const float x1 = acc[mt][0][4 * ih + jj] * sc, x2 = acc[mt][0][8 + 4 * ih + jj] * sc;
+            o1[jj] = x1 * cc[jj] - x2 * sn[jj]; o2[jj] = x1 * sn[jj] + x2 * cc[jj];
+          }
+          *(f32x4*)(dst + j0) = o1; *(f32x4*)(dst + 16 + j0) = o2;
+          u32x2 w1, w2; w1.x = pk_bf16(o1[0], o1[1]); w1.y = pk_bf16(o1[2], o1[3]); w2.x = pk_bf16(o2[0], o2[1]); w2.y = pk_bf16(o2[2], o2[3]);
+          *(u32x2*)(dkb + j0) = w1; *(u32x2*)(dkb + 16 + j0) = w2;
+        }
+      }
+    }
+    }
+
+    };
+    gemm_stream(p.xb, 1024, p.WinT, 1024, 16, lds, 0, tile_fn, rs_fn, epi);
   }
 }
 
@@ -370,32 +467,49 @@
     p.E[(size_t)it * 64 + lane] = make_float2(hr, hi);
   }
   float* rs = (float*)(lds + 65536);
-  for (int ti = bid; ti < 528 * 6; ti += nb) {
-    const int tm = ti / 6, tn = ti % 6, m0 = tm * 128, n0 = tn * 128;
-    __syncthreads();
-    rowscale_load(rs, p.cq_part, 12, 1.f / 768.f, m0);
-    f32x16 acc[2][2];
-    gemm_core(p.cq, 768, p.WqT, 768, 12, m0, n0, lds, acc, 0, nullptr);
-    int t2 = tid(); asm volatile("" : "+v"(t2)); const int lane2 = t2 & 63, wid2 = t2 >> 6, wm = wid2 >> 1, wn = wid2 & 1, r = lane2 & 31, hh = lane2 >> 5;
+  {
+    auto tile_fn = [&](int j, int& m0, int& n0) -> bool { const int li = (int)(blockIdx.x >> 3) + j * (int)(gridDim.x >> 3); const int ti_ = li / 6, tj_ = li - ti_ * 6; const int tbig = ti_ * 8 + (int)(blockIdx.x & 7); if (tbig >= 528) return false; m0 = tbig * 128; n0 = tj_ * 128; return true; };
+    auto rs_fn = [&](int m0, int t) -> float2 { float sm = 0.f; for (int q = 0; q < 3; ++q) { const f32x4 v = *(const f32x4*)(p.cq_part + (size_t)(m0 + t) * 12 + 4 * q); sm += (v[0] + v[1]) + (v[2] + v[3]); } return make_float2(rsqrtf(sm * (1.f / 768.f) + EPS), 0.f); };
+    auto epi = [&](f32x16 (&acc)[2][2], int m0, int n0, const float* rs) {
+    const int tn = n0 >> 7; (void)tn;
+    EPI_IDS
     const float qs = 0.10206207261596577f * 1.4426950408889634f;
 #pragma unroll
-    for (int mt = 0; mt < 2; ++mt)
+    for (int mt = 0; mt < 2; ++mt) {
+      const int rl = wm * 64 + mt * 32 + r, row = m0 + rl;
+      const float sc = rs[rl] * qs;
+      const float* rp = (const float*)(p.rope + pos_of(row) * 16);
 #pragma unroll
       for (int nt = 0; nt < 2; ++nt) {
         const int cb = n0 + wn * 64 + nt * 32;
-        const bool isrope = (cb % 96) == 64;
-#pragma unroll
-        for (int i = 0; i < 16; ++i) {
-          const int rl = wm * 64 + mt * 32 + crow(i, hh), row = m0 + rl;
-          float v = acc[mt][nt][i] * rs[rl];
-          if (isrope) {
-            const float other = __shfl_xor(v, 16);
-            const float2 cs = p.rope[pos_of(row) * 16 + (r & 15)];
-            v = (r < 16) ? (v * cs.x - other * cs.y) : (other * cs.y + v * cs.x);
+        bf16_t* qd = p.Q + (size_t)row * 768 + cb;
+        if ((cb % 96) == 64) {
+#pragma unroll
+          for (int ih = 0; ih < 2; ++ih) {
+            const int j0 = 8 * ih + 4 * hh;
+            const f32x4 c01 = *(const f32x4*)(rp + 2 * j0), c23 = *(const f32x4*)(rp + 2 * j0 + 4);
+            const float cc[4] = {c01[0], c01[2], c23[0], c23[2]}, sn[4] = {c01[1], c01[3], c23[1], c23[3]};
+            float o1[4], o2[4];
+#pragma unroll
+            for (int jj = 0; jj < 4; ++jj) {
+              const float x1 = acc[mt][nt][4 * ih + jj] * sc, x2 = acc[mt][nt][8 + 4 * ih + jj] * sc;
+              o1[jj] = x1 * cc[jj] - x2 * sn[jj]; o2[jj] = x1 * sn[jj] + x2 * cc[jj];
+            }
+            u32x2 w1, w2; w1.x = pk_bf16(o1[0], o1[1]); w1.y = pk_bf16(o1[2], o1[3]); w2.x = pk_bf16(o2[0], o2[1]); w2.y = pk_bf16(o2[2], o2[3]);
+            *(u32x2*)(qd + j0) = w1; *(u32x2*)(qd + 16 + j0) = w2;
           }
-          p.Q[(size_t)row * 768 + cb + r] = f2bf(v * qs);
+        } else {
+#pragma unroll
+          for (int i4 = 0; i4 < 4; ++i4) {
+            u32x2 w; w.x = pk_bf16(acc[mt][nt][4 * i4] * sc, acc[mt][nt][4 * i4 + 1] * sc); w.y = pk_bf16(acc[mt][nt][4 * i4 + 2] * sc, acc[mt][nt][4 * i4 + 3] * sc);
+            *(u32x2*)(qd + 8 * i4 + 4 * hh) = w;
+          }
         }
       }
+    }
+
+    };
+    gemm_stream(p.cq, 768, p.WqT, 768, 12, lds, 0, tile_fn, rs_fn, epi);
   }
 }
 
@@ -406,48 +520,64 @@
     const int b = it >> 5, g = it & 31;
     const float2 l64 = p.lam64[g * 64 + lane];
     float sr = 0.f, si = 0.f;
-    for (int c = 0; c < 128; ++c) {
-      const size_t idx = ((size_t)((b * 128 + c) * 32 + g)) * 64 + lane;
-      p.S[idx] = make_float2(sr, si);
-      const float2 e = p.E[idx];
-      const float nr = l64.x * sr - l64.y * si + e.x, ni = l64.x * si + l64.y * sr + e.y;
-      sr = nr; si = ni;
-    }
-  }
-  for (int ti = bid; ti < 1552 * 4; ti += nb) {
-    const int tm = ti >> 2, tn = ti & 3, m0 = tm * 128, n0 = tn * 128;
-    f32x16 acc[2][2];
-    gemm_core(p.latb, 256, p.WkT, 256, 4, m0, n0, lds, acc, 0, nullptr);
-    int t2 = tid(); asm volatile("" : "+v"(t2)); const int lane2 = t2 & 63, wid2 = t2 >> 6, wm = wid2 >> 1, wn = wid2 & 1, r = lane2 & 31, hh = lane2 >> 5;
-#pragma unroll
-    for (int mt = 0; mt < 2; ++mt)
+    const size_t base = ((size_t)(b * 128) * 32 + g) * 64 + lane;
+    for (int c0 = 0; c0 < 128; c0 += 16) {
+      float2 e[16];
+#pragma unroll
+      for (int j = 0; j < 16; ++j) e[j] = p.E[base + (size_t)(c0 + j) * 2048];
+#pragma unroll
+      for (int j = 0; j < 16; ++j) {
+        p.S[base + (size_t)(c0 + j) * 2048] = make_float2(sr, si);
+        const float nr = l64.x * sr - l64.y * si + e[j].x, ni = l64.x * si + l64.y * sr + e[j].y;
+        sr = nr; si = ni;
+      }
+    }
+  }
+  {
+    auto tile_fn = [&](int j, int& m0, int& n0) -> bool { const int li = (int)(blockIdx.x >> 3) + j * (int)(gridDim.x >> 3); const int ti_ = li / 4, tj_ = li - ti_ * 4; const int tbig = ti_ * 8 + (int)(blockIdx.x & 7); if (tbig >= 1552) return false; m0 = tbig * 128; n0 = tj_ * 128; return true; };
+    auto rs_fn = [&](int m0, int t) -> float2 { return make_float2(0.f, 0.f); };
+    auto epi = [&](f32x16 (&acc)[2][2], int m0, int n0, const float* rs) {
+    const int tn = n0 >> 7; (void)tn;
+    EPI_IDS
+#pragma unroll
+    for (int mt = 0; mt < 2; ++mt) {
+      const int row = m0 + wm * 64 + mt * 32 + r;
 #pragma unroll
       for (int nt = 0; nt < 2; ++nt)
 #pragma unroll
-        for (int i = 0; i < 16; ++i) {
-          const int row = m0 + wm * 64 + mt * 32 + crow(i, hh);
-          p.Kn[(size_t)row * 512 + n0 + wn * 64 + nt * 32 + r] = f2bf(acc[mt][nt][i]);
-        }
-  }
-  for (int ti = bid; ti < 1552 * 4; ti += nb) {
-    const int tn = ti >> 2, tm = ti & 3, m0 = tm * 128, n0 = tn * 128;
-    f32x16 acc[2][2];
-    gemm_core(p.WvT, 256, p.latb, 256, 4, m0, n0, lds, acc, 0, nullptr);
-    int t2 = tid(); asm volatile("" : "+v"(t2)); const int lane2 = t2 & 63, wid2 = t2 >> 6, wm = wid2 >> 1, wn = wid2 & 1, r = lane2 & 31, hh = lane2 >> 5;
-#pragma unroll
-    for (int nt = 0; nt < 2; ++nt) {
-      const int kr = n0 + wn * 64 + nt * 32 + r;
-      size_t cbase; int S;
-      if (kr < NTP) { cbase = (size_t)(kr >> 13) * 512 * 8192 + (kr & 8191); S = 8192; }
-      else { const int k2 = kr - NTP, b = k2 / SKS, tt = k2 - b * SKS; cbase = VT_S_OFF + (size_t)b * 512 * SKS + tt; S = SKS; }
-#pragma unroll
-      for (int mt = 0; mt < 2; ++mt)
-#pragma unroll
-        for (int i = 0; i < 16; ++i) {
-          const int hd = m0 + wm * 64 + mt * 32 + crow(i, hh);
-          p.Vt[cbase + (size_t)hd * S] = f2bf(acc[mt][nt][i]);
-        }
-    }
+        for (int i4 = 0; i4 < 4; ++i4) {
+          u32x2 w; w.x = pk_bf16(acc[mt][nt][4 * i4], acc[mt][nt][4 * i4 + 1]); w.y = pk_bf16(acc[mt][nt][4 * i4 + 2], acc[mt][nt][4 * i4 + 3]);
+          *(u32x2*)(p.Kn + (size_t)row * 512 + n0 + wn * 64 + nt * 32 + 8 * i4 + 4 * hh) = w;
+        }
+    }
+
+    };
+    gemm_stream(p.latb, 256, p.WkT, 256, 4, lds, 0, tile_fn, rs_fn, epi);
+  }
+  {
+    auto tile_fn = [&](int j, int& m0, int& n0) -> bool { const int li = (int)(blockIdx.x >> 3) + j * (int)(gridDim.x >> 3); const int ti_ = li / 4, tj_ = li - ti_ * 4; const int tbig = ti_ * 8 + (int)(blockIdx.x & 7); if (tbig >= 1552) return false; n0 = tbig * 128; m0 = tj_ * 128; return true; };
+    auto rs_fn = [&](int m0, int t) -> float2 { return make_float2(0.f, 0.f); };
+    auto epi = [&](f32x16 (&acc)[2][2], int m0, int n0, const float* rs) {
+    const int tn = n0 >> 7; (void)tn;
+    EPI_IDS
+#pragma unroll
+    for (int nt = 0; nt < 2; ++nt)
+#pragma unroll
+      for (int i4 = 0; i4 < 4; ++i4) {
+        const int kr = n0 + wn * 64 + nt * 32 + 8 * i4 + 4 * hh;
+        size_t cbase; int S;
+        if (kr < NTP) { cbase = (size_t)(kr >> 13) * 512 * 8192 + (kr & 8191); S = 8192; }
+        else { const int k2 = kr - NTP, b = k2 / SKS, tt = k2 - b * SKS; cbase = VT_S_OFF + (size_t)b * 512 * SKS + tt; S = SKS; }
+#pragma unroll
+        for (int mt = 0; mt < 2; ++mt) {
+          const int hd = m0 + wm * 64 + mt * 32 + r;
+          u32x2 w; w.x = pk_bf16(acc[mt][nt][4 * i4], acc[mt][nt][4 * i4 + 1]); w.y = pk_bf16(acc[mt][nt][4 * i4 + 2], acc[mt][nt][4 * i4 + 3]);
+          *(u32x2*)(p.Vt + cbase + (size_t)hd * S) = w;
+        }
+      }
+
+    };
+    gemm_stream(p.WvT, 256, p.latb, 256, 4, lds, 0, tile_fn, rs_fn, epi);
   }
 }
 
@@ -592,13 +722,13 @@
   }
 }
 
-DI void phase4(const Params& p, char* lds) {
+DI void phase4(const Params& p, char* lds, int qidx) {
   const int t = tid(), lane = t & 63, wid = t >> 6;
   const int nb = gridDim.x, bid = blockIdx.x;
   int* nxt = (int*)(lds + 65536);
   for (;;) {
     __syncthreads();
-    if (t == 0) *nxt = atomicAdd(p.counters, 1);
+    if (t == 0) *nxt = atomicAdd(p.counters + qidx, 1);
     __syncthreads();
     const int it = *nxt;
     if (it >= 256 + 64 * NQQ) break;
@@ -623,36 +753,45 @@
 }
 
 DI void phase5(const Params& p, char* lds) {
-  for (int ti = blockIdx.x; ti < 528 * 4; ti += gridDim.x) {
-    const int tm = ti >> 2, tn = ti & 3, m0 = tm * 128, n0 = tn * 128;
-    f32x16 acc[2][2];
-    gemm_core(p.ssm_y, 512, p.WgT, 512, 8, m0, n0, lds, acc, 0, nullptr);
+  {
+    auto tile_fn = [&](int j, int& m0, int& n0) -> bool { const int li = (int)(blockIdx.x >> 3) + j * (int)(gridDim.x >> 3); const int ti_ = li / 4, tj_ = li - ti_ * 4; const int tbig = ti_ * 8 + (int)(blockIdx.x & 7); if (tbig >= 528) return false; m0 = tbig * 128; n0 = tj_ * 128; return true; };
+    auto rs_fn = [&](int m0, int t) -> float2 { return make_float2(0.f, 0.f); };
+    auto epi = [&](f32x16 (&acc)[2][2], int m0, int n0, const float* rs) {
+    const int tn = n0 >> 7; (void)tn;
     { EPI_IDS
 #pragma unroll
-    for (int mt = 0; mt < 2; ++mt)
-#pragma unroll
-      for (int i = 0; i < 16; ++i) {
-        const int row = m0 + wm * 64 + mt * 32 + crow(i, hh);
-        float ss = 0.f;
-#pragma unroll
-        for (int nt = 0; nt < 2; ++nt) {
-          const int col = n0 + wn * 64 + nt * 32 + r;
-          const float y = bf2f(p.ssm_y[(size_t)row * 512 + col]);
-          const float o = y / (1.f + __expf(-acc[mt][nt][i]));
-          ss += o * o;
-          p.mix[(size_t)row * 1024 + 512 + col] = f2bf(o);
-        }
-        ss = half_reduce(ss);
-        if (r == 0) p.ssm_part[(size_t)row * 8 + tn * 2 + wn] = ss;
-      }
-    }
+    for (int mt = 0; mt < 2; ++mt) {
+      const int row = m0 + wm * 64 + mt * 32 + r;
+      float ss = 0.f;
+#pragma unroll
+      for (int nt = 0; nt < 2; ++nt)
+#pragma unroll
+        for (int i4 = 0; i4 < 4; ++i4) {
+          const int col = n0 + wn * 64 + nt * 32 + 8 * i4 + 4 * hh;
+          const u32x2 yv = *(const u32x2*)(p.ssm_y + (size_t)row * 512 + col);
+          const float y0 = __uint_as_float(yv.x << 16), y1 = __uint_as_float(yv.x & 0xffff0000u), y2 = __uint_as_float(yv.y << 16), y3 = __uint_as_float(yv.y & 0xffff0000u);
+          const float o0 = y0 / (1.f + __expf(-acc[mt][nt][4 * i4])), o1 = y1 / (1.f + __expf(-acc[mt][nt][4 * i4 + 1]));
+          const float o2 = y2 / (1.f + __expf(-acc[mt][nt][4 * i4 + 2])), o3 = y3 / (1.f + __expf(-acc[mt][nt][4 * i4 + 3]));
+          ss += o0 * o0 + o1 * o1 + o2 * o2 + o3 * o3;
+          u32x2 w; w.x = pk_bf16(o0, o1); w.y = pk_bf16(o2, o3);
+          *(u32x2*)(p.mix + (size_t)row * 1024 + 512 + col) = w;
+        }
+      ss += __shfl_xor(ss, 32);
+      if (hh == 0) p.ssm_part[(size_t)row * 8 + tn * 2 + wn] = ss;
+    }
+    }
+
+    };
+    gemm_stream(p.ssm_y, 512, p.WgT, 512, 8, lds, 0, tile_fn, rs_fn, epi);
   }
 }
 
 DI void phase6(const Params& p, char* lds) {
   float* rsS = (float*)(lds + 65536); float* ratio = rsS + 128;
-  for (int ti = blockIdx.x; ti < 528 * 8; ti += gridDim.x) {
-    const int tm = ti >> 3, tn = ti & 7, m0 = tm * 128, n0 = tn * 128;
+  const int xb_ = blockIdx.x & 7, xl_ = blockIdx.x >> 3, nbx_ = gridDim.x >> 3;
+  for (int j = 0;; ++j) {
+    const int li6 = xl_ + j * nbx_, tm = (li6 >> 3) * 8 + xb_, tn = li6 & 7, m0 = tm * 128, n0 = tn * 128;
+    if (tm >= 528) break;
     __syncthreads();
     if (tid() < 128) {
       const int t = tid(); const int row = m0 + t; float sa = 0.f, sb = 0.f;
@@ -664,76 +803,93 @@
     gemm_core(p.mix, 1024, p.WoT, 1024, 16, m0, n0, lds, acc, 8, ratio);
     { EPI_IDS
 #pragma unroll
-    for (int mt = 0; mt < 2; ++mt)
-#pragma unroll
-      for (int i = 0; i < 16; ++i) {
-        const int rl = wm * 64 + mt * 32 + crow(i, hh), row = m0 + rl;
-        const float sc = rsS[rl];
-        const float* xr = xrow(p, row);
-        float ss = 0.f;
-#pragma unroll
-        for (int nt = 0; nt < 2; ++nt) {
-          const int col = n0 + wn * 64 + nt * 32 + r;
-          const float hv = xr[col] + acc[mt][nt][i] * sc;
-          ss += hv * hv;
-          p.out[OFF_Y + (size_t)row * 1024 + col] = hv;
-          p.hb[(size_t)row * 1024 + col] = f2bf(hv);
-        }
-        ss = half_reduce(ss);
-        if (r == 0) p.h_part[(size_t)row * 16 + tn * 2 + wn] = ss;
-      }
+    for (int mt = 0; mt < 2; ++mt) {
+      const int rl = wm * 64 + mt * 32 + r, row = m0 + rl;
+      const float sc = rsS[rl];
+      const float* xr = xrow(p, row);
+      float ss = 0.f;
+#pragma unroll
+      for (int nt = 0; nt < 2; ++nt)
+#pragma unroll
+        for (int i4 = 0; i4 < 4; ++i4) {
+          const int col = n0 + wn * 64 + nt * 32 + 8 * i4 + 4 * hh;
+          const f32x4 xv = *(const f32x4*)(xr + col);
+          f32x4 hv;
+#pragma unroll
+          for (int jj = 0; jj < 4; ++jj) { hv[jj] = xv[jj] + acc[mt][nt][4 * i4 + jj] * sc; ss += hv[jj] * hv[jj]; }
+          *(f32x4*)(p.out + OFF_Y + (size_t)row * 1024 + col) = hv;
+          u32x2 w; w.x = pk_bf16(hv[0], hv[1]); w.y = pk_bf16(hv[2], hv[3]);
+          *(u32x2*)(p.hb + (size_t)row * 1024 + col) = w;
+        }
+      ss += __shfl_xor(ss, 32);
+      if (hh == 0) p.h_part[(size_t)row * 16 + tn * 2 + wn] = ss;
+    }
     }
   }
 }
 
 DI void phase7(const Params& p, char* lds) {
   float* rs = (float*)(lds + 65536);
-  for (int ti = blockIdx.x; ti < 528 * 32; ti += gridDim.x) {
-    const int tm = ti >> 5, tn = ti & 31, m0 = tm * 128, n0 = tn * 128;
-    __syncthreads();
-    rowscale_load(rs, p.h_part, 16, 1.f / 1024.f, m0);
-    f32x16 acc[2][2];
-    gemm_core(p.hb, 1024, p.WuT, 1024, 16, m0, n0, lds, acc, 0, nullptr);
+  const int xb_ = blockIdx.x & 7, xl_ = blockIdx.x >> 3, nbx_ = gridDim.x >> 3;
+  {
+    auto tile_fn = [&](int j, int& m0, int& n0) -> bool { const int tm = j * (nbx_ >> 2) + (xl_ >> 2); if (tm >= 528) return false; m0 = tm * 128; n0 = (xb_ * 4 + (xl_ & 3)) * 128; return true; };
+    auto rs_fn = [&](int m0, int t) -> float2 { float sm = 0.f; for (int q = 0; q < 4; ++q) { const f32x4 v = *(const f32x4*)(p.h_part + (size_t)(m0 + t) * 16 + 4 * q); sm += (v[0] + v[1]) + (v[2] + v[3]); } return make_float2(rsqrtf(sm * (1.f / 1024.f) + EPS), 0.f); };
+    auto epi = [&](f32x16 (&acc)[2][2], int m0, int n0, const float* rs) {
+    const int tn = n0 >> 7; (void)tn;
     { EPI_IDS
 #pragma unroll
-    for (int mt = 0; mt < 2; ++mt)
-#pragma unroll
-      for (int i = 0; i < 16; ++i) {
-        const int rl = wm * 64 + mt * 32 + crow(i, hh), row = m0 + rl;
-        const float sc = rs[rl];
-#pragma unroll
-        for (int nt = 0; nt < 2; ++nt) {
-          const float v = fmaxf(acc[mt][nt][i] * sc, 0.f);
-          p.act[(size_t)row * 4096 + n0 + wn * 64 + nt * 32 + r] = f2bf(v * v);
-        }
-      }
-    }
+    for (int mt = 0; mt < 2; ++mt) {
+      const int rl = wm * 64 + mt * 32 + r, row = m0 + rl;
+      const float sc = rs[rl];
+#pragma unroll
+      for (int nt = 0; nt < 2; ++nt)
+#pragma unroll
+        for (int i4 = 0; i4 < 4; ++i4) {
+          float v[4];
+#pragma unroll
+          for (int jj = 0; jj < 4; ++jj) { const float a = fmaxf(acc[mt][nt][4 * i4 + jj] * sc, 0.f); v[jj] = a * a; }
+          u32x2 w; w.x = pk_bf16(v[0], v[1]); w.y = pk_bf16(v[2], v[3]);
+          { const int col = n0 + wn * 64 + nt * 32 + 8 * i4 + 4 * hh;
+            *(u32x2*)(p.act + (((size_t)(row >> 7) * 64 + (col >> 6)) * 128 + (row & 127)) * 64 + (col & 63)) = w; }
+        }
+    }
+    }
+
+    };
+    gemm_stream(p.hb, 1024, p.WuT, 1024, 16, lds, 0, tile_fn, rs_fn, epi);
   }
 }
 
 DI void phase8(const Params& p, char* lds) {
-  for (int ti = blockIdx.x; ti < 528 * 8; ti += gridDim.x) {
-    const int tm = ti >> 3, tn = ti & 7, m0 = tm * 128, n0 = tn * 128;
-    f32x16 acc[2][2];
-    gemm_core(p.act, 4096, p.WdT, 4096, 64, m0, n0, lds, acc, 0, nullptr);
+  const int xb_ = blockIdx.x & 7, xl_ = blockIdx.x >> 3, nbx_ = gridDim.x >> 3;
+  {
+    auto tile_fn = [&](int j, int& m0, int& n0) -> bool { const int li = (int)(blockIdx.x >> 3) + j * (int)(gridDim.x >> 3); const int ti_ = li / 8, tj_ = li - ti_ * 8; const int tbig = ti_ * 8 + (int)(blockIdx.x & 7); if (tbig >= 528) return false; m0 = tbig * 128; n0 = tj_ * 128; return true; };
+    auto rs_fn = [&](int m0, int t) -> float2 { return make_float2(0.f, 0.f); };
+    auto epi = [&](f32x16 (&acc)[2][2], int m0, int n0, const float* rs) {
+    const int tn = n0 >> 7; (void)tn;
     { EPI_IDS
 #pragma unroll
-    for (int mt = 0; mt < 2; ++mt)
-#pragma unroll
-      for (int i = 0; i < 16; ++i) {
-        const int row = m0 + wm * 64 + mt * 32 + crow(i, hh);
-        float ss = 0.f;
-#pragma unroll
-        for (int nt = 0; nt < 2; ++nt) {
-          const size_t idx = OFF_Y + (size_t)row * 1024 + n0 + wn * 64 + nt * 32 + r;
-          const float ov = p.out[idx] + acc[mt][nt][i];
-          ss += ov * ov;
-          p.out[idx] = ov;
-        }
-        ss = half_reduce(ss);
-        if (r == 0) p.out_part[(size_t)row * 16 + tn * 2 + wn] = ss;
-      }
-    }
+    for (int mt = 0; mt < 2; ++mt) {
+      const int row = m0 + wm * 64 + mt * 32 + r;
+      float ss = 0.f;
+#pragma unroll
+      for (int nt = 0; nt < 2; ++nt)
+#pragma unroll
+        for (int i4 = 0; i4 < 4; ++i4) {
+          float* yp = p.out + OFF_Y + (size_t)row * 1024 + n0 + wn * 64 + nt * 32 + 8 * i4 + 4 * hh;
+          f32x4 ov = *(const f32x4*)yp;
+#pragma unroll
+          for (int jj = 0; jj < 4; ++jj) { ov[jj] += acc[mt][nt][4 * i4 + jj]; ss += ov[jj] * ov[jj]; }
+          *(f32x4*)yp = ov;
+          if (i4 == 1 || i4 == 3) __builtin_amdgcn_sched_barrier(0);
+        }
+      ss += __shfl_xor(ss, 32);
+      if (hh == 0) p.out_part[(size_t)row * 16 + tn * 2 + wn] = ss;
+    }
+    }
+
+    };
+    gemm_stream<true>(p.act, 4096, p.WdT, 4096, 64, lds, 0, tile_fn, rs_fn, epi);
   }
 }
 
@@ -752,6 +908,20 @@
       *(f32x4*)(y + lane * 4 + 256 * j) = v;
     }
   }
+}
+
+DI void grid_barrier(unsigned* cnt, unsigned target) {
+  asm volatile("s_waitcnt vmcnt(0)" ::: "memory");
+  __syncthreads();
+  if (tid() == 0) {
+    __builtin_amdgcn_fence(__ATOMIC_RELEASE, "agent");
+    asm volatile("s_waitcnt vmcnt(0)" ::: "memory");
+    __hip_atomic_fetch_add(cnt, 1u, __ATOMIC_RELAXED, __HIP_MEMORY_SCOPE_AGENT);
+    while (__hip_atomic_load(cnt, __ATOMIC_RELAXED, __HIP_MEMORY_SCOPE_AGENT) < target) __builtin_amdgcn_s_sleep(2);
+  }
+  __syncthreads();
+  __builtin_amdgcn_fence(__ATOMIC_ACQUIRE, "agent");
+  asm volatile("s_waitcnt vmcnt(0)" ::: "memory");
 }
 
 template <bool COOP>
@@ -766,14 +936,21 @@
       case 1: phase1(p, lds); break;
       case 2: phase2(p, lds); break;
       case 3: phase3(p, lds); break;
-      case 4: phase4(p, lds); break;
+      case 4: phase4(p, lds, 0); break;
       case 5: phase5(p, lds); break;
       case 6: phase6(p, lds); break;
       case 7: phase7(p, lds); break;
       case 8: phase8(p, lds); break;
       default: phase9(p); break;
     }
-    if (COOP) { if (ph + 1 < p.ph_hi) cg::this_grid().sync(); }
+#ifdef DOUBLE_PHASE
+    if (ph == DOUBLE_PHASE) {
+      __syncthreads();
+      switch (ph) { case 0: phase0(p, lds); break; case 1: phase1(p, lds); break; case 2: phase2(p, lds); break; case 3: phase3(p, lds); break; case 4: phase4(p, lds, 1); break;
+                    case 5: phase5(p, lds); break; case 6: phase6(p, lds); break; case 7: phase7(p, lds); break; default: break; }
+    }
+#endif
+    if (COOP) { if (ph + 1 < p.ph_hi) { if (ph == 0) cg::this_grid().sync(); else grid_barrier((unsigned*)p.counters + 32, (unsigned)ph * gridDim.x); } }
   }
 }
 
@@ -828,7 +1005,8 @@
   p.hb = (bf16_t*)(base + aHb);
   if (aHb + (size_t)NT * 1024 * 2 > aSsmY || total > ws_size) { fprintf(stderr, "workspace layout error: total %zu ws %zu\n", total, ws_size); return; }
 
-  const int MULTI = 1;
+  const int MULTI = 0;
+  hipMemsetAsync(p.counters, 0, 256, stream);
   if (MULTI) {
     for (int ph = 0; ph < NPHASE; ++ph) {
       p.ph_lo = ph; p.ph_hi = ph + 1;
```
